# Performance work log

Hardware: AMD Instinct MI355X
Metric: run time of the kernel (lower is better)

## Reference

```python
"""Hybrid diffusion / flow-matching backbone trunk: DEPTH layers of parallel head groups.

Each layer: adaLN-modulated pre-RMSNorm -> ONE combined input projection whose columns are
partitioned among four head groups (A windowed GQA with sinks, B bidirectional Hyena order-2
long convolution, C bidirectional chunkwise mLSTM, D differential attention) -> concatenation
-> ONE output projection -> gated residual; then adaLN-modulated pre-RMSNorm -> expert-choice
routed SwiGLU experts -> gated residual. Context tokens form an un-noised prefix passing through
the same weights (modulated by c_ctx, reading only context); latent tokens read context + latent.

Inputs: x (BATCH, SEQ, D_MODEL), c (BATCH, D_MODEL), ctx (BATCH, CTX_LEN, D_MODEL), c_ctx (D_MODEL,),
plus per-layer weights stacked on a leading DEPTH axis. Output: (BATCH, SEQ, D_MODEL).
"""
import math
import jax
import jax.numpy as jnp
from jax import lax
import numpy as np

D_MODEL = 1024
BATCH = 16
SEQ = 4096
DEPTH = 4

CTX_LEN = 256
GRID_W = 64
D_MIX = D_MODEL
GROUP_W = D_MIX // 4
H_A = 4
HKV_A = 2
G_A = H_A // HKV_A
DH_A = GROUP_W // H_A
WINDOW = 128
BLK = 128
HY_W = GROUP_W
HY_ORDER = 2
HY_SHORT = 3
HY_BANDS = 16
HY_EMB = 1 + 2 * HY_BANDS
HY_HID = 64
HY_TARGET = 1e-2
HY_FAST = 0.3
HY_SLOW = 1.5
H_C = 4
DH_C = GROUP_W // H_C
CHUNK_C = 64
H_D = 4
DH_D = GROUP_W // (2 * H_D)
N_EXPERTS = 16
EC_CAPACITY = 2
D_EXPERT = D_MODEL
ROPE_BASE = 10000.0
EPS = 1e-6
NEG = -1e30
IN_SPLITS = (H_A * DH_A, HKV_A * DH_A, HKV_A * DH_A,
             3 * HY_W,
             H_C * DH_C, H_C * DH_C, H_C * DH_C, H_C * DH_C,
             4 * H_C,
             2 * H_D * DH_D, 2 * H_D * DH_D, 2 * H_D * DH_D)
IN_WIDTH = sum(IN_SPLITS)


def _rms(x, g):
    xf = x.astype(jnp.float32)
    y = xf * lax.rsqrt(jnp.mean(xf * xf, axis=-1, keepdims=True) + EPS)
    return y.astype(x.dtype) * g.astype(x.dtype)


def _split_cols(p):
    return jnp.split(p, np.cumsum(IN_SPLITS)[:-1].tolist(), axis=-1)


def _axial_tables(T, dh):
    rows = T // GRID_W
    r = jnp.broadcast_to(jnp.arange(rows, dtype=jnp.float32)[:, None], (rows, GRID_W)).reshape(T)
    col = jnp.broadcast_to(jnp.arange(GRID_W, dtype=jnp.float32)[None, :], (rows, GRID_W)).reshape(T)
    nf = dh // 4
    inv = ROPE_BASE ** (-jnp.arange(nf, dtype=jnp.float32) / nf)
    ang = jnp.stack([r[:, None] * inv, col[:, None] * inv], axis=1)
    return jnp.cos(ang), jnp.sin(ang)


def _rope2d(x, cos, sin):
    nf = x.shape[-1] // 4
    xr = x.reshape(*x.shape[:-1], 2, 2, nf)
    bshape = (x.shape[1],) + (1,) * (x.ndim - 3) + (2, nf)
    c = cos.reshape(bshape).astype(x.dtype)
    s = sin.reshape(bshape).astype(x.dtype)
    a, b = xr[..., 0, :], xr[..., 1, :]
    return jnp.stack([a * c - b * s, b * c + a * s], axis=-2).reshape(x.shape)


def _sink_softmax(s, sink):
    m = jnp.maximum(jnp.max(s, axis=-1, keepdims=True), sink)
    p = jnp.exp(s - m)
    return p / (jnp.sum(p, axis=-1, keepdims=True) + jnp.exp(sink - m))


def _window_gqa(qc, kc, vc, ql, kl, vl, q_gain, k_gain, sink, cos, sin, ctx_out):
    B, T = ql.shape[:2]
    S = kc.shape[1]
    nb = T // BLK
    scale = DH_A ** -0.5
    sink_hg = sink.astype(jnp.float32).reshape(HKV_A, G_A, 1, 1)
    kc = _rms(kc.reshape(B, S, HKV_A, DH_A), k_gain)
    vc = vc.reshape(B, S, HKV_A, DH_A)
    ql = _rope2d(_rms(ql.reshape(B, T, H_A, DH_A), q_gain), cos, sin)
    kl = _rope2d(_rms(kl.reshape(B, T, HKV_A, DH_A), k_gain), cos, sin)
    qb = ql.reshape(B, nb, BLK, HKV_A, G_A, DH_A)

    def windows(t):
        tp = jnp.pad(t, ((0, 0), (BLK, BLK), (0, 0), (0, 0))).reshape(B, nb + 2, BLK, HKV_A, DH_A)
        return jnp.concatenate([tp[:, :-2], tp[:, 1:-1], tp[:, 2:]], axis=2)

    kw = windows(kl)
    vw = windows(vl.reshape(B, T, HKV_A, DH_A))
    kpos = jnp.arange(-BLK, T + BLK).reshape(nb + 2, BLK)
    kpos = jnp.concatenate([kpos[:-2], kpos[1:-1], kpos[2:]], axis=1)
    qpos = jnp.arange(T).reshape(nb, BLK)
    valid = ((jnp.abs(qpos[:, :, None] - kpos[:, None, :]) <= WINDOW)
             & (kpos >= 0)[:, None, :] & (kpos < T)[:, None, :])
    s_loc = jnp.einsum('bnqhgd,bnkhd->bnhgqk', qb, kw).astype(jnp.float32) * scale
    s_loc = jnp.where(valid[None, :, None, None], s_loc, NEG)
    s_ctx = jnp.einsum('bnqhgd,bkhd->bnhgqk', qb, kc).astype(jnp.float32) * scale
    p = _sink_softmax(jnp.concatenate([s_loc, s_ctx], axis=-1), sink_hg).astype(vl.dtype)
    nk = 3 * BLK
    ol = (jnp.einsum('bnhgqk,bnkhd->bnqhgd', p[..., :nk], vw)
          + jnp.einsum('bnhgqk,bkhd->bnqhgd', p[..., nk:], vc)).reshape(B, T, H_A * DH_A)
    oc = None
    if ctx_out:
        qcg = _rms(qc.reshape(B, S, H_A, DH_A), q_gain).reshape(B, S, HKV_A, G_A, DH_A)
        sc = jnp.einsum('bqhgd,bkhd->bhgqk', qcg, kc).astype(jnp.float32) * scale
        pc = _sink_softmax(sc, sink_hg).astype(vc.dtype)
        oc = jnp.einsum('bhgqk,bkhd->bqhgd', pc, vc).reshape(B, S, H_A * DH_A)
    return oc, ol


def _hyena_spectra(L, fw1, fb1, freq, fw2, fb2, fw3):
    f32 = jnp.float32
    t = jnp.linspace(0.0, 1.0, L, dtype=f32)[:, None]
    w = 2.0 * math.pi * jnp.arange(L, dtype=f32)[:, None] / L
    bands = jnp.linspace(1e-4, HY_BANDS - 1, HY_BANDS, dtype=f32)
    z = jnp.concatenate([t, jnp.cos(bands * w), -jnp.sin(bands * w)], axis=-1)
    fr = freq.astype(f32)
    h = jnp.sin(fr * (z @ fw1.astype(f32) + fb1.astype(f32)))
    h = jnp.sin(fr * (h @ fw2.astype(f32) + fb2.astype(f32)))
    h = (h @ fw3.astype(f32)).reshape(L, 2, HY_ORDER, HY_W)
    deltas = jnp.abs(jnp.linspace(math.log(HY_TARGET) / HY_SLOW, math.log(HY_TARGET) / HY_FAST, HY_W, dtype=f32))
    h = h * jnp.exp(-t * deltas)[:, None, None, :]
    two_sided = jnp.concatenate([h[:, 0], jnp.zeros((1, HY_ORDER, HY_W), f32), jnp.flip(h[1:, 1], axis=0)], axis=0)
    two_sided = two_sided * lax.rsqrt(jnp.sum(two_sided * two_sided, axis=0, keepdims=True) + EPS)
    return jnp.fft.rfft(two_sided, axis=0)


def _fftconv(z, spec, bias):
    L = z.shape[1]
    zf = z.astype(jnp.float32)
    y = jnp.fft.irfft(jnp.fft.rfft(zf, n=2 * L, axis=1) * spec, n=2 * L, axis=1)[:, :L]
    return (y + zf * bias.astype(jnp.float32)).astype(z.dtype)


def _hyena_mixer(uc, ul, conv_w, fw1, fb1, freq, fw2, fb2, fw3, bias, ctx_out):
    def run(u):
        L = u.shape[1]
        up = jnp.pad(u, ((0, 0), (1, 1), (0, 0)))
        u = conv_w[0] * up[:, 0:L] + conv_w[1] * up[:, 1:L + 1] + conv_w[2] * up[:, 2:L + 2]
        v, x1, x2 = jnp.split(u, 3, axis=-1)
        spec = _hyena_spectra(L, fw1, fb1, freq, fw2, fb2, fw3)
        z = v
        for n, gate in enumerate((x1, x2)):
            z = gate * _fftconv(z, spec[:, n], bias[n])
        return z
    return (run(uc) if ctx_out else None), run(ul)


def _mlstm_scan(q, k, v, ig, lf, state, emit):
    B, H, T, d = q.shape
    nc = T // CHUNK_C

    def chunks(t):
        return jnp.moveaxis(t.reshape(B, H, nc, CHUNK_C, *t.shape[3:]), 2, 0)

    tril = jnp.tril(jnp.ones((CHUNK_C, CHUNK_C), dtype=bool))

    def step(carry, xs):
        C, n, m = carry
        qc, kc, vc, ic, fc = xs
        b = jnp.cumsum(fc, axis=-1)
        g_end = b[..., -1:] - b + ic
        m_new = jnp.maximum(b[..., -1] + m, jnp.max(g_end, axis=-1))
        w_prev = jnp.exp(b[..., -1] + m - m_new)
        w_tok = jnp.exp(g_end - m_new[..., None])
        C_new = w_prev[..., None, None] * C + jnp.einsum('bhs,bhse,bhsk->bhek', w_tok, vc, kc)
        n_new = w_prev[..., None] * n + jnp.einsum('bhs,bhsk->bhk', w_tok, kc)
        if not emit:
            return (C_new, n_new, m_new), None
        logw = jnp.where(tril, b[..., :, None] - b[..., None, :] + ic[..., None, :], NEG)
        inter = b + m[..., None]
        m_t = jnp.maximum(inter, jnp.max(logw, axis=-1))
        w_in = jnp.exp(inter - m_t)
        s = jnp.einsum('bhtk,bhsk->bhts', qc, kc) * jnp.exp(logw - m_t[..., None])
        num = w_in[..., None] * jnp.einsum('bhek,bhtk->bhte', C, qc) + jnp.einsum('bhts,bhse->bhte', s, vc)
        den = w_in * jnp.einsum('bhk,bhtk->bht', n, qc) + jnp.sum(s, axis=-1)
        h = num / jnp.maximum(jnp.abs(den), jnp.exp(-m_t))[..., None]
        return (C_new, n_new, m_new), h

    carry, hs = lax.scan(step, state, tuple(chunks(t) for t in (q, k, v, ig, lf)))
    if not emit:
        return None, carry
    return jnp.moveaxis(hs, 0, 2).reshape(B, H, T, d), carry


def _mlstm_mixer(pc, pl, b_gate, norm_gain, ctx_out):
    f32 = jnp.float32

    def prep(q, k, v, g):
        B, L = q.shape[:2]

        def heads(t):
            return jnp.swapaxes(t.reshape(B, L, H_C, DH_C), 1, 2).astype(f32)

        gates = jnp.moveaxis(g.reshape(B, L, 4, H_C).astype(f32) + b_gate.astype(f32), 1, -1)
        return heads(q), heads(k) * DH_C ** -0.5, heads(v), gates

    qc, kc, vc, oc_pre, gc = pc
    ql, kl, vl, ol_pre, gl = pl
    Qc, Kc, Vc, Gc = prep(qc, kc, vc, gc)
    Ql, Kl, Vl, Gl = prep(ql, kl, vl, gl)
    B = ql.shape[0]
    s0 = (jnp.zeros((B, H_C, DH_C, DH_C), f32), jnp.zeros((B, H_C, DH_C), f32), jnp.zeros((B, H_C), f32))
    lsig = jax.nn.log_sigmoid

    def flip(t):
        return jnp.flip(t, axis=2)

    hcf, sf = _mlstm_scan(Qc, Kc, Vc, Gc[:, 0], lsig(Gc[:, 2]), s0, ctx_out)
    hlf, _ = _mlstm_scan(Ql, Kl, Vl, Gl[:, 0], lsig(Gl[:, 2]), sf, True)
    hcb, sb = _mlstm_scan(flip(Qc), flip(Kc), flip(Vc), flip(Gc[:, 1]), flip(lsig(Gc[:, 3])), s0, ctx_out)
    hlb, _ = _mlstm_scan(flip(Ql), flip(Kl), flip(Vl), flip(Gl[:, 1]), flip(lsig(Gl[:, 3])), sb, True)

    def out(h, o_pre):
        B_, L = o_pre.shape[:2]
        h = jnp.swapaxes(h, 1, 2)
        o = jax.nn.sigmoid(o_pre.reshape(B_, L, H_C, DH_C).astype(f32))
        return (o * _rms(h, norm_gain)).astype(o_pre.dtype).reshape(B_, L, H_C * DH_C)

    yl = out(hlf + flip(hlb), ol_pre)
    yc = out(hcf + flip(hcb), oc_pre) if ctx_out else None
    return yc, yl


def _diff_attn(qc, kc, vc, ql, kl, vl, q_gain, k_gain, lq1, lk1, lq2, lk2, sub_gain, lam_init, cos, sin, ctx_out):
    B, T = ql.shape[:2]
    S = kc.shape[1]
    nb = T // BLK
    scale = DH_D ** -0.5
    f32 = jnp.float32
    lam = (jnp.exp(jnp.sum(lq1.astype(f32) * lk1.astype(f32)))
           - jnp.exp(jnp.sum(lq2.astype(f32) * lk2.astype(f32))) + lam_init)
    kc = _rms(kc.reshape(B, S, H_D, 2, DH_D), k_gain)
    vc = vc.reshape(B, S, H_D, 2 * DH_D)
    ql = _rope2d(_rms(ql.reshape(B, T, H_D, 2, DH_D), q_gain), cos, sin)
    kl = _rope2d(_rms(kl.reshape(B, T, H_D, 2, DH_D), k_gain), cos, sin)
    k_all = jnp.concatenate([kl, kc], axis=1)
    v_all = jnp.concatenate([vl.reshape(B, T, H_D, 2 * DH_D), vc], axis=1)

    def attend(q, k, v):
        s = jnp.einsum('bqhcd,bkhcd->bhcqk', q, k).astype(f32) * scale
        p = jax.nn.softmax(s, axis=-1)
        a = (p[:, :, 0] - lam * p[:, :, 1]).astype(v.dtype)
        return jnp.einsum('bhqk,bkhe->bqhe', a, v)

    def post(o):
        return (_rms(o, sub_gain) * (1.0 - lam_init)).reshape(*o.shape[:2], H_D * 2 * DH_D)

    qb = jnp.moveaxis(ql.reshape(B, nb, BLK, H_D, 2, DH_D), 1, 0)
    ol = lax.map(lambda q: attend(q, k_all, v_all), qb)
    ol = post(jnp.moveaxis(ol, 0, 1).reshape(B, T, H_D, 2 * DH_D))
    oc = post(attend(_rms(qc.reshape(B, S, H_D, 2, DH_D), q_gain), kc, vc)) if ctx_out else None
    return oc, ol


def _expert_choice_ffn(h, w_router, w_g, w_u, w_d):
    B, T, D = h.shape
    cap = (EC_CAPACITY * T) // N_EXPERTS
    aff = jax.nn.softmax((h @ w_router).astype(jnp.float32), axis=-1)
    gate, idx = lax.top_k(jnp.swapaxes(aff, 1, 2), cap)
    bidx = jnp.arange(B)[:, None, None]
    xe = h[bidx, idx]
    a = jnp.einsum('becd,edf->becf', xe, w_g)
    u = jnp.einsum('becd,edf->becf', xe, w_u)
    y = jnp.einsum('becf,efd->becd', jax.nn.silu(a) * u, w_d) * gate[..., None].astype(h.dtype)
    return jnp.zeros_like(h).at[bidx, idx].add(y)


def setup_inputs(seed: int = 0) -> dict:
    key = jax.random.key(seed)
    ks = iter(list(jax.random.split(key, 48)))
    f32 = jnp.float32

    def nrm(shape, s):
        return jax.random.normal(next(ks), shape, f32) * s

    def gain(shape):
        return 1.0 + nrm(shape, 0.05)

    L, D = DEPTH, D_MODEL
    b_gate = jnp.concatenate([nrm((L, 2, H_C), 0.1),
                              jnp.linspace(3.0, 6.0, H_C, dtype=f32) + nrm((L, 2, H_C), 0.1)], axis=1)
    return {
        'x': nrm((BATCH, SEQ, D), 1.0),
        'c': nrm((BATCH, D), 1.0),
        'ctx': nrm((BATCH, CTX_LEN, D), 1.0),
        'c_ctx': nrm((D,), 1.0),
        'w_ada': nrm((L, D, 6 * D), 0.5 * D ** -0.5),
        'b_ada': nrm((L, 6 * D), 0.02),
        'norm1_g': gain((L, D)),
        'norm2_g': gain((L, D)),
        'w_in': nrm((L, D, IN_WIDTH), D ** -0.5),
        'b_gate': b_gate,
        'a_qnorm': gain((L, DH_A)),
        'a_knorm': gain((L, DH_A)),
        'a_sink': nrm((L, H_A), 0.5),
        'hy_conv': nrm((L, HY_SHORT, 3 * HY_W), HY_SHORT ** -0.5),
        'hy_fw1': nrm((L, HY_EMB, HY_HID), HY_EMB ** -0.5),
        'hy_fb1': nrm((L, HY_HID), 0.02),
        'hy_freq': gain((L, HY_HID)),
        'hy_fw2': nrm((L, HY_HID, HY_HID), HY_HID ** -0.5),
        'hy_fb2': nrm((L, HY_HID), 0.02),
        'hy_fw3': nrm((L, HY_HID, 2 * HY_ORDER * HY_W), HY_HID ** -0.5),
        'hy_bias': nrm((L, HY_ORDER, HY_W), 0.5),
        'ml_norm': gain((L, DH_C)),
        'd_qnorm': gain((L, DH_D)),
        'd_knorm': gain((L, DH_D)),
        'd_lq1': nrm((L, DH_D), 0.1),
        'd_lk1': nrm((L, DH_D), 0.1),
        'd_lq2': nrm((L, DH_D), 0.1),
        'd_lk2': nrm((L, DH_D), 0.1),
        'd_subnorm': gain((L, 2 * DH_D)),
        'w_out': nrm((L, D_MIX, D), D_MIX ** -0.5),
        'w_router': nrm((L, D, N_EXPERTS), D ** -0.5),
        'w_e_gate': nrm((L, N_EXPERTS, D, D_EXPERT), D ** -0.5),
        'w_e_up': nrm((L, N_EXPERTS, D, D_EXPERT), D ** -0.5),
        'w_e_down': nrm((L, N_EXPERTS, D_EXPERT, D), D_EXPERT ** -0.5),
    }


def reference(x, c, ctx, c_ctx, w_ada, b_ada, norm1_g, norm2_g, w_in, b_gate,
              a_qnorm, a_knorm, a_sink,
              hy_conv, hy_fw1, hy_fb1, hy_freq, hy_fw2, hy_fb2, hy_fw3, hy_bias,
              ml_norm, d_qnorm, d_knorm, d_lq1, d_lk1, d_lq2, d_lk2, d_subnorm,
              w_out, w_router, w_e_gate, w_e_up, w_e_down):
    T = x.shape[1]
    cos_a, sin_a = _axial_tables(T, DH_A)
    cos_d, sin_d = _axial_tables(T, DH_D)
    silu_c = jax.nn.silu(c)
    silu_cc = jax.nn.silu(c_ctx)
    for l in range(DEPTH):
        last = l == DEPTH - 1
        ctx_out = not last
        lam_init = 0.8 - 0.6 * math.exp(-0.3 * l)
        mod_l = (silu_c @ w_ada[l] + b_ada[l])[:, None, :]
        mod_c = (silu_cc @ w_ada[l] + b_ada[l])[None, None, :]
        sh1l, sc1l, gt1l, sh2l, sc2l, gt2l = jnp.split(mod_l, 6, axis=-1)
        sh1c, sc1c, gt1c, sh2c, sc2c, gt2c = jnp.split(mod_c, 6, axis=-1)

        hl = _rms(x, norm1_g[l]) * (1.0 + sc1l) + sh1l
        hc = _rms(ctx, norm1_g[l]) * (1.0 + sc1c) + sh1c
        pl = _split_cols(hl @ w_in[l])
        pc = _split_cols(hc @ w_in[l])
        ya_c, ya_l = _window_gqa(pc[0], pc[1], pc[2], pl[0], pl[1], pl[2],
                                 a_qnorm[l], a_knorm[l], a_sink[l], cos_a, sin_a, ctx_out)
        yb_c, yb_l = _hyena_mixer(pc[3], pl[3], hy_conv[l], hy_fw1[l], hy_fb1[l], hy_freq[l],
                                  hy_fw2[l], hy_fb2[l], hy_fw3[l], hy_bias[l], ctx_out)
        yc_c, yc_l = _mlstm_mixer(pc[4:9], pl[4:9], b_gate[l], ml_norm[l], ctx_out)
        yd_c, yd_l = _diff_attn(pc[9], pc[10], pc[11], pl[9], pl[10], pl[11],
                                d_qnorm[l], d_knorm[l], d_lq1[l], d_lk1[l], d_lq2[l], d_lk2[l],
                                d_subnorm[l], lam_init, cos_d, sin_d, ctx_out)
        x = x + gt1l * (jnp.concatenate([ya_l, yb_l, yc_l, yd_l], axis=-1) @ w_out[l])

        x = x + gt2l * _expert_choice_ffn(_rms(x, norm2_g[l]) * (1.0 + sc2l) + sh2l,
                                          w_router[l], w_e_gate[l], w_e_up[l], w_e_down[l])
        if ctx_out:
            ctx = ctx + gt1c * (jnp.concatenate([ya_c, yb_c, yc_c, yd_c], axis=-1) @ w_out[l])
            ctx = ctx + gt2c * _expert_choice_ffn(_rms(ctx, norm2_g[l]) * (1.0 + sc2c) + sh2c,
                                                  w_router[l], w_e_gate[l], w_e_up[l], w_e_down[l])
    return x
```

## Files before the change

kernel.hip:

```cpp
#define DUPMASK 0
#include <hip/hip_runtime.h>
#include <stdint.h>
#include <stdio.h>

typedef unsigned short bf16_t;
typedef short bf16x8 __attribute__((ext_vector_type(8)));
typedef short s16x4 __attribute__((ext_vector_type(4)));
typedef float f32x4 __attribute__((ext_vector_type(4)));
typedef float f32x16 __attribute__((ext_vector_type(16)));
typedef unsigned u32x4 __attribute__((ext_vector_type(4)));
typedef unsigned u32x2 __attribute__((ext_vector_type(2)));
#define LAS __attribute__((address_space(3)))

#define NB 16
#define TL 4096
#define TCX 256
#define DM 1024
#define NROWL 65536
#define NROWC 4096
#define NROW 69632
#define PW 2304
#define INW 3088
#define NEXP 16
#define CAPL 512
#define CAPC 32
#define SLOTS_E 8704
#define NSLOT 139264
#define DEPTH 4
#define NTHR 512
#define LDS_BYTES 155648
#define EPSF 1e-6f
#define LOG2E 1.4426950408889634f

constexpr size_t al256(size_t x) { return (x + 255) & ~size_t(255); }
constexpr size_t WS_BAR   = 0;
constexpr size_t WS_MOD   = al256(WS_BAR + 16384);
constexpr size_t MOD_BYTES = al256((size_t)17 * 6144 * 4);
constexpr size_t WS_HID2L = al256(WS_MOD + 2 * MOD_BYTES);
constexpr size_t WS_HID2C = al256(WS_HID2L + (size_t)4096 * 64 * 4);
constexpr size_t WS_GATES = al256(WS_HID2C + (size_t)256 * 64 * 4);
constexpr size_t WS_AFF   = al256(WS_GATES + (size_t)NROW * 16 * 4);
constexpr size_t WS_SROW  = al256(WS_AFF + (size_t)NROW * 16 * 4);
constexpr size_t WS_SGATE = al256(WS_SROW + (size_t)NSLOT * 4);
constexpr size_t WS_INV   = al256(WS_SGATE + (size_t)NSLOT * 4);
constexpr size_t WS_MLS   = al256(WS_INV + (size_t)NROW * 16 * 4);
constexpr size_t WS_FBUF  = al256(WS_MLS + (size_t)128 * 68 * 4 * 4);
constexpr size_t WS_CTX   = al256(WS_FBUF + (size_t)256 * 8256 * 2);
constexpr size_t WS_U     = al256(WS_CTX + (size_t)NROWC * DM * 4);
constexpr size_t WS_WOUT  = al256(WS_U + (size_t)(NROW + 3072) * DM * 2);
constexpr size_t WS_WGU   = al256(WS_WOUT + (size_t)DM * DM * 2);
constexpr size_t WS_WD    = al256(WS_WGU + (size_t)NEXP * 2048 * DM * 2);
constexpr size_t WS_P     = al256(WS_WD + (size_t)NEXP * DM * DM * 2);
constexpr size_t WS_UT    = al256(WS_P + (size_t)NROW * PW * 2);
constexpr size_t WS_XE    = al256(WS_UT + (size_t)768 * NROW * 2);
constexpr size_t WS_END   = al256(WS_XE + (size_t)NSLOT * DM * 2);
constexpr size_t WS_HID   = WS_P;
constexpr size_t WS_MLA   = WS_XE;
constexpr size_t WS_MLN   = al256(WS_MLA + (size_t)128 * 68 * 4096 * 2);
constexpr size_t WS_YT    = al256(WS_MLN + (size_t)128 * 68 * 64 * 4);
static_assert(WS_YT + (size_t)256 * NROW * 2 <= WS_END, "alias overflow");
static_assert((size_t)NSLOT * DM * 2 <= (size_t)NROW * PW * 2, "hid alias overflow");

struct Params {
    const float* in[34];
    float* out;
    unsigned char* ws;
};
enum { I_X = 0, I_C, I_CTX, I_CCTX, I_WADA, I_BADA, I_N1G, I_N2G, I_WIN, I_BGATE, I_AQN, I_AKN, I_ASINK, I_HYCONV, I_FW1, I_FB1, I_FREQ, I_FW2, I_FB2, I_FW3,
       I_HYBIAS, I_MLNORM, I_DQN, I_DKN, I_LQ1, I_LK1, I_LQ2, I_LK2, I_DSUB, I_WOUT, I_WROUTER, I_WEG, I_WEU, I_WED };

__device__ __forceinline__ int my_tid() { int t = threadIdx.x; asm volatile("" : "+v"(t)); return t; }
#define GAS __attribute__((address_space(1)))
__device__ __forceinline__ unsigned char* launder_ws(unsigned char* q) { GAS unsigned char* g = (GAS unsigned char*)q; asm volatile("" : "+s"(g)); return (unsigned char*)g; }
#define CAS __attribute__((address_space(4)))
__device__ __forceinline__ const float* pin_ptr(int i) { const CAS char* ka = (const CAS char*)__builtin_amdgcn_kernarg_segment_ptr(); asm volatile("" : "+s"(ka));
    const GAS float* g = *(const GAS float* const CAS*)(ka + 8 * i); return (const float*)g; }
#define PIN(i) pin_ptr(i)
#define POUT() ((float*)pin_ptr(34))
__device__ __forceinline__ float bf2f(bf16_t v) { return __uint_as_float((unsigned)v << 16); }
__device__ __forceinline__ bf16_t f2bf(float f) { unsigned u = __float_as_uint(f); u += 0x7fffu + ((u >> 16) & 1u); return (bf16_t)(u >> 16); }
__device__ __forceinline__ unsigned pack_bf16(float lo, float hi) { return (unsigned)f2bf(lo) | ((unsigned)f2bf(hi) << 16); }
__device__ __forceinline__ float bflo(unsigned w) { return __uint_as_float(w << 16); }
__device__ __forceinline__ float bfhi(unsigned w) { return __uint_as_float(w & 0xffff0000u); }
__device__ __forceinline__ float wave_sum(float v) {
#pragma unroll
    for (int o = 32; o >= 1; o >>= 1) v += __shfl_xor(v, o);
    return v;
}
__device__ __forceinline__ float wave_max(float v) {
#pragma unroll
    for (int o = 32; o >= 1; o >>= 1) v = fmaxf(v, __shfl_xor(v, o));
    return v;
}
__device__ __forceinline__ float fast_exp2(float x) { return __builtin_amdgcn_exp2f(x); }
__device__ __forceinline__ float log_sigmoid(float x) { return fminf(x, 0.f) - log1pf(expf(-fabsf(x))); }

#define XB_TMO      128
#define XB_XCNT(j)  (256  + 64 * (j))
#define XB_XSUB(j)  (1280 + 64 * (j))
#define XB_XGEN(j)  (2304 + 64 * (j))
#define XB_TOP      3328
#define XB_TOPGEN   3392
#define XCD_BAR_WORDS 3456
#define XB_SPIN_CAP (1u << 22)

__device__ __forceinline__ unsigned xb_ld(unsigned* p)              { return __hip_atomic_load(p, __ATOMIC_RELAXED, __HIP_MEMORY_SCOPE_AGENT); }
__device__ __forceinline__ unsigned xb_add(unsigned* p, unsigned v) { return __hip_atomic_fetch_add(p, v, __ATOMIC_RELAXED, __HIP_MEMORY_SCOPE_AGENT); }
__device__ __forceinline__ unsigned xb_xcc_id() { return (unsigned)__builtin_amdgcn_s_getreg((3 << 11) | 20) & 0xFu; }
#define XB_SPIN(cond, bar) do { unsigned _sp = 0; while (cond) { __builtin_amdgcn_s_sleep(1); \
    if ((++_sp & 255u) == 0u) { if (xb_ld(&(bar)[XB_TMO])) break; if (_sp > XB_SPIN_CAP) { atomicAdd(&(bar)[XB_TMO], 1u); break; } } } } while (0)

struct XcdBarrier { unsigned* bar; unsigned x; volatile LAS unsigned* st; };

__device__ __forceinline__ XcdBarrier xcd_barrier_post(unsigned* bar, volatile LAS unsigned* st) {
    XcdBarrier b; b.bar = bar; b.x = xb_xcc_id(); b.st = st;
    if (threadIdx.x == 0) (void)xb_add(&bar[XB_XCNT(b.x)], 1u);
    return b;
}
__device__ __forceinline__ void xcd_barrier_complete(unsigned* bar, unsigned x, unsigned& nloc, unsigned& nx) {
    const unsigned G = gridDim.x * gridDim.y * gridDim.z;
    unsigned sum, cnt, mine, sp = 0u;
    for (;;) {
        sum = 0u; cnt = 0u; mine = 0u;
#pragma unroll
        for (unsigned j = 0; j < 16; ++j) { const unsigned c = xb_ld(&bar[XB_XCNT(j)]); sum += c; cnt += (c > 0u) ? 1u : 0u; mine = (j == x) ? c : mine; }
        if (sum == G) break;
        __builtin_amdgcn_s_sleep(1);
        if ((++sp & 255u) == 0u) { if (xb_ld(&bar[XB_TMO])) break; if (sp > XB_SPIN_CAP) { atomicAdd(&bar[XB_TMO], 1u); break; } }
    }
    nloc = mine > 0u ? mine : 1u; nx = cnt > 0u ? cnt : 1u;
}
__device__ __forceinline__ void xcd_barrier(const XcdBarrier& b) {
    asm volatile("s_waitcnt vmcnt(0)" ::: "memory");
    __syncthreads();
    if (threadIdx.x == 0) {
        unsigned* bar = b.bar;
        __builtin_amdgcn_s_waitcnt(0);
        unsigned nloc = b.st[0], nx = b.st[1];
        if (nloc == 0u) { xcd_barrier_complete(bar, b.x, nloc, nx); b.st[0] = nloc; b.st[1] = nx; }
        const unsigned old = xb_add(&bar[XB_XSUB(b.x)], 1u);
        const unsigned gen = old / nloc;
        if (old + 1u == (gen + 1u) * nloc) {
            __builtin_amdgcn_fence(__ATOMIC_RELEASE, "agent");
            asm volatile("s_waitcnt vmcnt(0)" ::: "memory");
            const unsigned og = xb_add(&bar[XB_TOP], 1u);
            const unsigned tg = og / nx;
            if (og + 1u == (tg + 1u) * nx) xb_add(&bar[XB_TOPGEN], 1u);
            else XB_SPIN(xb_ld(&bar[XB_TOPGEN]) == tg, bar);
            __builtin_amdgcn_fence(__ATOMIC_ACQUIRE, "agent");
            xb_add(&bar[XB_XGEN(b.x)], 1u);
            asm volatile("s_waitcnt vmcnt(0)" ::: "memory");
        } else {
            XB_SPIN(xb_ld(&bar[XB_XGEN(b.x)]) == gen, bar);
            __builtin_amdgcn_fence(__ATOMIC_ACQUIRE, "agent");
            asm volatile("s_waitcnt vmcnt(0)" ::: "memory");
        }
    }
    __syncthreads();
}

namespace pg8 {
constexpr int BM = 256, BK = 64, HALF = 128, HTB = HALF * BK * 2, STAGE_BYTES = 8 * HTB, NXCD = 8, WGM = 8;
__host__ __device__ __forceinline__ int lds_byte(int r, int c) { const int st = (r >> 4) * 2 + (c >> 5), rr = r & 15, cc = c & 31, ob = rr * 64 + cc * 2; return st * 1024 + (ob ^ (((ob >> 9) & 1) << 5)); }
__host__ __device__ __forceinline__ void stage_rc(int b, int& R, int& C) { const int st = b / 1024, sb = b % 1024, swz = sb ^ (((sb >> 9) & 1) << 5); R = (st >> 1) * 16 + swz / 64; C = (st & 1) * 32 + (swz % 64) / 2; }
__host__ __device__ __forceinline__ int perm32(int rho) { const int n = rho >> 4, i = rho & 15; return 8 * (i >> 2) + 4 * n + (i & 3); }
struct Unit { int pm, pn; };
struct Gemm { const bf16_t* A; const bf16_t* Bt; int M, N, K; };
__device__ __forceinline__ unsigned cvt_pk_bf16(float lo, float hi) { unsigned r; asm volatile("v_cvt_pk_bf16_f32 %0, %1, %2" : "=v"(r) : "v"(lo), "v"(hi)); return r; }

__device__ __forceinline__ void static_unit(int L, int nM, int nN, int& pm, int& pn) {
    const int nwg = nM * nN; int wgid = L;
    { const int q = nwg / NXCD, r = nwg % NXCD, xcd = wgid % NXCD, off = wgid / NXCD; wgid = (xcd < r ? xcd * (q + 1) : r * (q + 1) + (xcd - r) * q) + off; }
    const int nig = WGM * nN, gid = wgid / nig, fm = gid * WGM, gsz = (nM - fm) < WGM ? (nM - fm) : WGM;
    pm = fm + ((wgid % nig) % gsz); pn = (wgid % nig) / gsz;
}

template <class Epi, class Sched>
__device__ __forceinline__ void gemm_phase(LAS unsigned char* lds, const Gemm g, const Sched& S, const Epi& E) {
    const int tid = my_tid(), wid = __builtin_amdgcn_readfirstlane(tid >> 6), lane = tid & 63, wr = wid >> 2, wc = wid & 3, fr = lane & 15, fq = lane >> 4;
    const int K = g.K, nt = K / BK;
    unsigned voffA[2], voffB[2];
#pragma unroll
    for (int i = 0; i < 2; ++i) { int R, C; stage_rc(tid * 16 + i * 8192, R, C); const int Rb = Epi::PERM ? ((R & ~31) + perm32(R & 31)) : R;
        voffA[i] = (unsigned)(R * K + C) * 2u; voffB[i] = (unsigned)(Rb * K + C) * 2u; }
    const size_t kstep = (size_t)(BK * 2);
    const size_t hstep = (size_t)HALF * K * 2;
    const size_t tstep = 2 * hstep;
    const unsigned ldsw = (unsigned)wid * 1024u;
    const int aoff = lds_byte(wr * 64 + fr, fq * 8), boff = lds_byte(wc * 32 + fr, fq * 8);
#define PG8_SA(b, h) (((b) * 2 + (h)) * HTB)
#define PG8_SB(b, h) ((4 + (b) * 2 + (h)) * HTB)
#define PG8_STAGE(bufoff, gbase, voff) do { _Pragma("unroll") for (int _i = 0; _i < 2; ++_i) \
        __builtin_amdgcn_global_load_lds((const unsigned*)((const char*)(gbase) + (voff)[_i]), (LAS unsigned*)(lds + (bufoff) + ldsw + _i * 8192), 16, 0, 0); } while (0)
#define PG8_LDA(dst, b, h) do { _Pragma("unroll") for (int m = 0; m < 4; ++m) _Pragma("unroll") for (int k = 0; k < 2; ++k) dst[m][k] = *(const LAS bf16x8*)(lds + PG8_SA(b, h) + aoff + m * 2048 + k * 1024); } while (0)
#define PG8_LDB(dst, b, h) do { _Pragma("unroll") for (int n = 0; n < 2; ++n) _Pragma("unroll") for (int k = 0; k < 2; ++k) dst[n][k] = *(const LAS bf16x8*)(lds + PG8_SB(b, h) + boff + n * 2048 + k * 1024); } while (0)
#define PG8_MMA(ai, bj, At, Bt) do { __builtin_amdgcn_s_setprio(1); _Pragma("unroll") for (int m = 0; m < 4; ++m) _Pragma("unroll") for (int n = 0; n < 2; ++n) _Pragma("unroll") for (int k = 0; k < 2; ++k) \
        acc[ai][bj][m][n] = __builtin_amdgcn_mfma_f32_16x16x32_bf16(Bt[n][k], At[m][k], acc[ai][bj][m][n], 0, 0, 0); __builtin_amdgcn_s_setprio(0); } while (0)
#define PG8_WAIT_V(n) asm volatile("s_waitcnt vmcnt(" #n ")" ::: "memory")
#define PG8_WAIT_L(n) asm volatile("s_waitcnt lgkmcnt(" #n ")" ::: "memory")
#define PG8_BAR __builtin_amdgcn_s_barrier()
#define PG8_SCHED __builtin_amdgcn_sched_barrier(0)
    Unit cur, nxt; int ui = 0;
    if (!S.next(0, cur)) return;
    f32x4 acc[2][2][4][2];
#pragma unroll
    for (int a = 0; a < 2; ++a)
#pragma unroll
        for (int b = 0; b < 2; ++b)
#pragma unroll
            for (int m = 0; m < 4; ++m)
#pragma unroll
                for (int n = 0; n < 2; ++n) acc[a][b][m][n] = (f32x4){0.f, 0.f, 0.f, 0.f};
    bf16x8 At[4][2], B0[2][2], B1[2][2];
    const char* cA = (const char*)g.A + (size_t)cur.pm * tstep; const char* cB = (const char*)g.Bt + (size_t)cur.pn * tstep;
    PG8_STAGE(PG8_SB(0, 0), cB, voffB); PG8_STAGE(PG8_SA(0, 0), cA, voffA); PG8_STAGE(PG8_SB(0, 1), cB + hstep, voffB); PG8_STAGE(PG8_SA(0, 1), cA + hstep, voffA);
    if (wr == 1) PG8_BAR;
    PG8_WAIT_V(4); PG8_BAR;
    PG8_STAGE(PG8_SB(1, 0), cB + kstep, voffB); PG8_STAGE(PG8_SA(1, 0), cA + kstep, voffA); PG8_STAGE(PG8_SB(1, 1), cB + hstep + kstep, voffB);
    PG8_WAIT_V(6); PG8_BAR;
    for (;;) {
        const bool has_next = S.next(ui + 1, nxt);
        const char* nA = has_next ? (const char*)g.A + (size_t)nxt.pm * tstep : cA; const char* nB = has_next ? (const char*)g.Bt + (size_t)nxt.pn * tstep : cB;
        for (int t = 0; t < nt; t += 2) {
            const bool last = (t == nt - 2);
            const char* a1 = cA + (size_t)(t + 1) * kstep;
            const char* a2 = last ? nA : cA + (size_t)(t + 2) * kstep; const char* b2 = last ? nB : cB + (size_t)(t + 2) * kstep;
            const char* a3 = a2 + kstep; const char* b3 = b2 + kstep;
            PG8_LDB(B0, 0, 0); PG8_SCHED; PG8_LDA(At, 0, 0); PG8_STAGE(PG8_SA(1, 1), a1 + hstep, voffA);
            PG8_WAIT_L(8); PG8_BAR; PG8_WAIT_L(0); PG8_MMA(0, 0, At, B0); PG8_BAR; PG8_SCHED;
            PG8_LDB(B1, 0, 1); PG8_STAGE(PG8_SB(0, 0), b2, voffB);
            PG8_BAR; PG8_WAIT_L(0); PG8_MMA(0, 1, At, B1); PG8_BAR;
            PG8_LDA(At, 0, 1); PG8_STAGE(PG8_SA(0, 0), a2, voffA);
            PG8_BAR; PG8_WAIT_L(0); PG8_MMA(1, 0, At, B0); PG8_BAR; PG8_SCHED;
            PG8_STAGE(PG8_SB(0, 1), b2 + hstep, voffB);
            PG8_WAIT_V(6); PG8_BAR; PG8_MMA(1, 1, At, B1); PG8_BAR;
            PG8_LDB(B0, 1, 0); PG8_SCHED; PG8_LDA(At, 1, 0); PG8_STAGE(PG8_SA(0, 1), a2 + hstep, voffA);
            PG8_WAIT_L(8); PG8_BAR; PG8_WAIT_L(0); PG8_MMA(0, 0, At, B0); PG8_BAR; PG8_SCHED;
            PG8_LDB(B1, 1, 1); PG8_STAGE(PG8_SB(1, 0), b3, voffB);
            PG8_BAR; PG8_WAIT_L(0); PG8_MMA(0, 1, At, B1); PG8_BAR;
            PG8_LDA(At, 1, 1); PG8_STAGE(PG8_SA(1, 0), a3, voffA);
            PG8_BAR; PG8_WAIT_L(0); PG8_MMA(1, 0, At, B0); PG8_BAR; PG8_SCHED;
            PG8_STAGE(PG8_SB(1, 1), b3 + hstep, voffB);
            PG8_WAIT_V(6); PG8_BAR; PG8_MMA(1, 1, At, B1); PG8_BAR;
        }
        E(acc, cur, wr, wc, fr, fq);
        if (!has_next) break;
#pragma unroll
        for (int a = 0; a < 2; ++a)
#pragma unroll
            for (int b = 0; b < 2; ++b)
#pragma unroll
                for (int m = 0; m < 4; ++m)
#pragma unroll
                    for (int n = 0; n < 2; ++n) acc[a][b][m][n] = (f32x4){0.f, 0.f, 0.f, 0.f};
        cur = nxt; cA = nA; cB = nB; ++ui;
    }
    PG8_WAIT_V(0);
    if (wr == 0) PG8_BAR;
    PG8_BAR;
#undef PG8_SA
#undef PG8_SB
#undef PG8_STAGE
#undef PG8_LDA
#undef PG8_LDB
#undef PG8_MMA
#undef PG8_WAIT_V
#undef PG8_WAIT_L
#undef PG8_BAR
#undef PG8_SCHED
}
template <class Epi, class Sched>
__device__ __forceinline__ void gemm_phase_gather(LAS unsigned char* lds, const Gemm g, const Sched& S, const Epi& E, const int* __restrict__ srow) {
    const int tid = my_tid(), wid = __builtin_amdgcn_readfirstlane(tid >> 6), lane = tid & 63, wr = wid >> 2, wc = wid & 3, fr = lane & 15, fq = lane >> 4;
    const int K = g.K, nt = K / BK;
    unsigned voffB[2];
#pragma unroll
    for (int i = 0; i < 2; ++i) { int R, C; stage_rc(tid * 16 + i * 8192, R, C); const int Rb = Epi::PERM ? ((R & ~31) + perm32(R & 31)) : R;
        voffB[i] = (unsigned)(Rb * K + C) * 2u; }
    unsigned gcur[2][2], gnxt[2][2];
#define PG8_LOADG(dst, u) do { const int _t = my_tid(); _Pragma("unroll") for (int _i = 0; _i < 2; ++_i) { int _R, _C; stage_rc(_t * 16 + _i * 8192, _R, _C); _Pragma("unroll") for (int _h = 0; _h < 2; ++_h) \
        dst[_h][_i] = (unsigned)srow[(u).pm * 256 + 128 * _h + _R] * (unsigned)(K * 2) + (unsigned)_C * 2u; } } while (0)
#define PG8_STAGEG(bufoff, gofs, kbyte) do { _Pragma("unroll") for (int _i = 0; _i < 2; ++_i) \
        __builtin_amdgcn_global_load_lds((const unsigned*)((const char*)g.A + (gofs)[_i] + (kbyte)), (LAS unsigned*)(lds + (bufoff) + ldsw + _i * 8192), 16, 0, 0); } while (0)
    const size_t kstep = (size_t)(BK * 2);
    const size_t hstep = (size_t)HALF * K * 2;
    const size_t tstep = 2 * hstep;
    const unsigned ldsw = (unsigned)wid * 1024u;
    const int aoff = lds_byte(wr * 64 + fr, fq * 8), boff = lds_byte(wc * 32 + fr, fq * 8);
#define PG8_SA(b, h) (((b) * 2 + (h)) * HTB)
#define PG8_SB(b, h) ((4 + (b) * 2 + (h)) * HTB)
#define PG8_STAGE(bufoff, gbase, voff) do { _Pragma("unroll") for (int _i = 0; _i < 2; ++_i) \
        __builtin_amdgcn_global_load_lds((const unsigned*)((const char*)(gbase) + (voff)[_i]), (LAS unsigned*)(lds + (bufoff) + ldsw + _i * 8192), 16, 0, 0); } while (0)
#define PG8_LDA(dst, b, h) do { _Pragma("unroll") for (int m = 0; m < 4; ++m) _Pragma("unroll") for (int k = 0; k < 2; ++k) dst[m][k] = *(const LAS bf16x8*)(lds + PG8_SA(b, h) + aoff + m * 2048 + k * 1024); } while (0)
#define PG8_LDB(dst, b, h) do { _Pragma("unroll") for (int n = 0; n < 2; ++n) _Pragma("unroll") for (int k = 0; k < 2; ++k) dst[n][k] = *(const LAS bf16x8*)(lds + PG8_SB(b, h) + boff + n * 2048 + k * 1024); } while (0)
#define PG8_MMA(ai, bj, At, Bt) do { __builtin_amdgcn_s_setprio(1); _Pragma("unroll") for (int m = 0; m < 4; ++m) _Pragma("unroll") for (int n = 0; n < 2; ++n) _Pragma("unroll") for (int k = 0; k < 2; ++k) \
        acc[ai][bj][m][n] = __builtin_amdgcn_mfma_f32_16x16x32_bf16(Bt[n][k], At[m][k], acc[ai][bj][m][n], 0, 0, 0); __builtin_amdgcn_s_setprio(0); } while (0)
#define PG8_WAIT_V(n) asm volatile("s_waitcnt vmcnt(" #n ")" ::: "memory")
#define PG8_WAIT_L(n) asm volatile("s_waitcnt lgkmcnt(" #n ")" ::: "memory")
#define PG8_BAR __builtin_amdgcn_s_barrier()
#define PG8_SCHED __builtin_amdgcn_sched_barrier(0)
    Unit cur, nxt; int ui = 0;
    if (!S.next(0, cur)) return;
    f32x4 acc[2][2][4][2];
#pragma unroll
    for (int a = 0; a < 2; ++a)
#pragma unroll
        for (int b = 0; b < 2; ++b)
#pragma unroll
            for (int m = 0; m < 4; ++m)
#pragma unroll
                for (int n = 0; n < 2; ++n) acc[a][b][m][n] = (f32x4){0.f, 0.f, 0.f, 0.f};
    bf16x8 At[4][2], B0[2][2], B1[2][2];
    const char* cB = (const char*)g.Bt + (size_t)cur.pn * tstep;
    PG8_LOADG(gcur, cur);
    PG8_STAGE(PG8_SB(0, 0), cB, voffB); PG8_STAGEG(PG8_SA(0, 0), gcur[0], 0); PG8_STAGE(PG8_SB(0, 1), cB + hstep, voffB); PG8_STAGEG(PG8_SA(0, 1), gcur[1], 0);
    if (wr == 1) PG8_BAR;
    PG8_WAIT_V(4); PG8_BAR;
    PG8_STAGE(PG8_SB(1, 0), cB + kstep, voffB); PG8_STAGEG(PG8_SA(1, 0), gcur[0], kstep); PG8_STAGE(PG8_SB(1, 1), cB + hstep + kstep, voffB);
    PG8_WAIT_V(6); PG8_BAR;
    for (;;) {
        const bool has_next = S.next(ui + 1, nxt);
        const char* nB = has_next ? (const char*)g.Bt + (size_t)nxt.pn * tstep : cB;
        if (has_next) PG8_LOADG(gnxt, nxt); else { gnxt[0][0] = gcur[0][0]; gnxt[0][1] = gcur[0][1]; gnxt[1][0] = gcur[1][0]; gnxt[1][1] = gcur[1][1]; }
        for (int t = 0; t < nt; t += 2) {
            const bool last = (t == nt - 2);
            const size_t k1 = (size_t)(t + 1) * kstep, k2 = last ? 0 : (size_t)(t + 2) * kstep, k3 = k2 + kstep;
            const char* b2 = last ? nB : cB + (size_t)(t + 2) * kstep; const char* b3 = b2 + kstep;
            unsigned g0[2], g1[2];
            g0[0] = last ? gnxt[0][0] : gcur[0][0]; g0[1] = last ? gnxt[0][1] : gcur[0][1]; g1[0] = last ? gnxt[1][0] : gcur[1][0]; g1[1] = last ? gnxt[1][1] : gcur[1][1];
            PG8_LDB(B0, 0, 0); PG8_SCHED; PG8_LDA(At, 0, 0); PG8_STAGEG(PG8_SA(1, 1), gcur[1], k1);
            PG8_WAIT_L(8); PG8_BAR; PG8_WAIT_L(0); PG8_MMA(0, 0, At, B0); PG8_BAR; PG8_SCHED;
            PG8_LDB(B1, 0, 1); PG8_STAGE(PG8_SB(0, 0), b2, voffB);
            PG8_BAR; PG8_WAIT_L(0); PG8_MMA(0, 1, At, B1); PG8_BAR;
            PG8_LDA(At, 0, 1); PG8_STAGEG(PG8_SA(0, 0), g0, k2);
            PG8_BAR; PG8_WAIT_L(0); PG8_MMA(1, 0, At, B0); PG8_BAR; PG8_SCHED;
            PG8_STAGE(PG8_SB(0, 1), b2 + hstep, voffB);
            PG8_WAIT_V(6); PG8_BAR; PG8_MMA(1, 1, At, B1); PG8_BAR;
            PG8_LDB(B0, 1, 0); PG8_SCHED; PG8_LDA(At, 1, 0); PG8_STAGEG(PG8_SA(0, 1), g1, k2);
            PG8_WAIT_L(8); PG8_BAR; PG8_WAIT_L(0); PG8_MMA(0, 0, At, B0); PG8_BAR; PG8_SCHED;
            PG8_LDB(B1, 1, 1); PG8_STAGE(PG8_SB(1, 0), b3, voffB);
            PG8_BAR; PG8_WAIT_L(0); PG8_MMA(0, 1, At, B1); PG8_BAR;
            PG8_LDA(At, 1, 1); PG8_STAGEG(PG8_SA(1, 0), g0, k3);
            PG8_BAR; PG8_WAIT_L(0); PG8_MMA(1, 0, At, B0); PG8_BAR; PG8_SCHED;
            PG8_STAGE(PG8_SB(1, 1), b3 + hstep, voffB);
            PG8_WAIT_V(6); PG8_BAR; PG8_MMA(1, 1, At, B1); PG8_BAR;
        }
        E(acc, cur, wr, wc, fr, fq);
        if (!has_next) break;
#pragma unroll
        for (int a = 0; a < 2; ++a)
#pragma unroll
            for (int b = 0; b < 2; ++b)
#pragma unroll
                for (int m = 0; m < 4; ++m)
#pragma unroll
                    for (int n = 0; n < 2; ++n) acc[a][b][m][n] = (f32x4){0.f, 0.f, 0.f, 0.f};
        cur = nxt; cB = nB; ++ui;
        gcur[0][0] = gnxt[0][0]; gcur[0][1] = gnxt[0][1]; gcur[1][0] = gnxt[1][0]; gcur[1][1] = gnxt[1][1];
    }
    PG8_WAIT_V(0);
    if (wr == 0) PG8_BAR;
    PG8_BAR;
#undef PG8_LOADG
#undef PG8_STAGEG
#undef PG8_SA
#undef PG8_SB
#undef PG8_STAGE
#undef PG8_LDA
#undef PG8_LDB
#undef PG8_MMA
#undef PG8_WAIT_V
#undef PG8_WAIT_L
#undef PG8_BAR
#undef PG8_SCHED
}
}
using pg8::Unit;
struct InProjOrder { int G, c;
    __device__ __forceinline__ bool next(int i, Unit& u) const {
        const int L = i * G + c; if (L >= 3264) return false;
        int pm, pn;
        if (L < 2448) { pg8::static_unit(L, 272, 9, pm, pn); u.pm = pm; u.pn = 272 + pn; }
        else { pg8::static_unit(L - 2448, 3, 272, pm, pn); u.pm = 281 + pm; u.pn = pn; }
        return true; } };
struct OutProjOrder { int G, c;
    __device__ __forceinline__ bool next(int i, Unit& u) const {
        const int L = i * G + c; if (L >= 1088) return false;
        pg8::static_unit(L, 272, 4, u.pm, u.pn); return true; } };
struct GateUpOrder { int G, c;
    __device__ __forceinline__ bool next(int i, Unit& u) const {
        const int L = i * G + c; if (L >= 4352) return false;
        const int e = L / 272; int pm, pn; pg8::static_unit(L - e * 272, 34, 8, pm, pn); u.pm = e * 34 + pm; u.pn = e * 8 + pn; return true; } };
struct DownOrder { int G, c;
    __device__ __forceinline__ bool next(int i, Unit& u) const {
        const int L = i * G + c; if (L >= 2176) return false;
        const int e = L / 136; int pm, pn; pg8::static_unit(L - e * 136, 34, 4, pm, pn); u.pm = e * 34 + pm; u.pn = e * 4 + pn; return true; } };

struct EpiInProj { static constexpr bool PERM = true; bf16_t* P; bf16_t* UT;
    __device__ __forceinline__ void operator()(const f32x4 (&acc)[2][2][4][2], const Unit& u, int wr, int wc, int fr, int fq) const {
        bf16_t* base; int ldc, rt, ct;
        if (u.pn >= 272) { base = P; ldc = PW; rt = u.pm; ct = u.pn - 272; } else { base = UT; ldc = NROW; rt = u.pm - 281; ct = u.pn; }
        const int row0 = rt * 256 + wr * 64 + fr, col0 = ct * 256 + wc * 32 + 8 * fq;
#pragma unroll
        for (int ai = 0; ai < 2; ++ai)
#pragma unroll
            for (int m = 0; m < 4; ++m) { bf16_t* rowp = base + (size_t)(row0 + ai * 128 + m * 16) * ldc + col0;
#pragma unroll
                for (int bj = 0; bj < 2; ++bj) { const f32x4 v0 = acc[ai][bj][m][0], v1 = acc[ai][bj][m][1];
                    u32x4 w; w.x = pg8::cvt_pk_bf16(v0[0], v0[1]); w.y = pg8::cvt_pk_bf16(v0[2], v0[3]); w.z = pg8::cvt_pk_bf16(v1[0], v1[1]); w.w = pg8::cvt_pk_bf16(v1[2], v1[3]);
                    *(u32x4*)(rowp + bj * 128) = w; } }
    } };
__device__ __forceinline__ float silu_mul(float g, float u) { return g * u * __builtin_amdgcn_rcpf(1.0f + fast_exp2(-g * LOG2E)); }
struct EpiGU { static constexpr bool PERM = true; bf16_t* HID;
    __device__ __forceinline__ void operator()(const f32x4 (&acc)[2][2][4][2], const Unit& u, int wr, int wc, int fr, int fq) const {
        const int row0 = u.pm * 256 + wr * 64 + fr, col0 = (u.pn & 7) * 128 + wc * 32 + 8 * fq;
#pragma unroll
        for (int ai = 0; ai < 2; ++ai)
#pragma unroll
            for (int m = 0; m < 4; ++m) { bf16_t* rowp = HID + (size_t)(row0 + ai * 128 + m * 16) * DM + col0;
                const f32x4 g0 = acc[ai][0][m][0], g1 = acc[ai][0][m][1], u0 = acc[ai][1][m][0], u1 = acc[ai][1][m][1];
                u32x4 w; w.x = pg8::cvt_pk_bf16(silu_mul(g0[0], u0[0]), silu_mul(g0[1], u0[1])); w.y = pg8::cvt_pk_bf16(silu_mul(g0[2], u0[2]), silu_mul(g0[3], u0[3]));
                w.z = pg8::cvt_pk_bf16(silu_mul(g1[0], u1[0]), silu_mul(g1[1], u1[1])); w.w = pg8::cvt_pk_bf16(silu_mul(g1[2], u1[2]), silu_mul(g1[3], u1[3]));
                *(u32x4*)rowp = w; }
    } };
struct EpiDown { static constexpr bool PERM = true; bf16_t* Y; const float* sgate;
    __device__ __forceinline__ void operator()(const f32x4 (&acc)[2][2][4][2], const Unit& u, int wr, int wc, int fr, int fq) const {
        const int row0 = u.pm * 256 + wr * 64 + fr, col0 = (u.pn & 3) * 256 + wc * 32 + 8 * fq;
#pragma unroll
        for (int ai = 0; ai < 2; ++ai)
#pragma unroll
            for (int m = 0; m < 4; ++m) { const int r = row0 + ai * 128 + m * 16; const float gt = sgate[r]; bf16_t* rowp = Y + (size_t)r * DM + col0;
#pragma unroll
                for (int bj = 0; bj < 2; ++bj) { const f32x4 v0 = acc[ai][bj][m][0] * gt, v1 = acc[ai][bj][m][1] * gt;
                    u32x4 w; w.x = pg8::cvt_pk_bf16(v0[0], v0[1]); w.y = pg8::cvt_pk_bf16(v0[2], v0[3]); w.z = pg8::cvt_pk_bf16(v1[0], v1[1]); w.w = pg8::cvt_pk_bf16(v1[2], v1[3]);
                    *(u32x4*)(rowp + bj * 128) = w; } }
    } };
struct EpiOut { static constexpr bool PERM = false; const float* srcL; const float* srcC; float* dstL; float* dstC; const float* MOD;
    __device__ __forceinline__ void operator()(const f32x4 (&acc)[2][2][4][2], const Unit& u, int wr, int wc, int fr, int fq) const {
        const float* src; float* dst; const float* gt; int rbase;
        if (u.pm < 256) { src = srcL; dst = dstL; rbase = u.pm * 256; gt = MOD + (size_t)(u.pm >> 4) * 6144 + 2048; }
        else { src = srcC; dst = dstC; rbase = (u.pm - 256) * 256; gt = MOD + (size_t)16 * 6144 + 2048; }
        const int row0 = rbase + wr * 64 + fr, col0 = u.pn * 256 + wc * 32 + 4 * fq;
        f32x4 gv[2][2];
#pragma unroll
        for (int bj = 0; bj < 2; ++bj)
#pragma unroll
            for (int n = 0; n < 2; ++n) gv[bj][n] = *(const f32x4*)(gt + col0 + bj * 128 + n * 16);
#pragma unroll
        for (int ai = 0; ai < 2; ++ai)
#pragma unroll
            for (int m = 0; m < 4; ++m) { const size_t off = (size_t)(row0 + ai * 128 + m * 16) * DM + col0;
#pragma unroll
                for (int bj = 0; bj < 2; ++bj)
#pragma unroll
                    for (int n = 0; n < 2; ++n) { const f32x4 s = *(const f32x4*)(src + off + bj * 128 + n * 16);
                        *(f32x4*)(dst + off + bj * 128 + n * 16) = s + gv[bj][n] * acc[ai][bj][m][n]; } }
    } };

__device__ __forceinline__ f32x16 mma32(const bf16_t* A, int lda, const bf16_t* Bt, int ldb, int K, f32x16 acc, int lane) {
    const int r = lane & 31, h = lane >> 5;
    const bf16_t* ap = A + r * lda + 8 * h; const bf16_t* bp = Bt + r * ldb + 8 * h;
    for (int k = 0; k < K; k += 16) {
        const bf16x8 a = *(const bf16x8*)(ap + k); const bf16x8 b = *(const bf16x8*)(bp + k);
        acc = __builtin_amdgcn_mfma_f32_32x32x16_bf16(a, b, acc, 0, 0, 0);
    }
    return acc;
}
#define CROW(reg, lane) (((reg) & 3) + 8 * ((reg) >> 2) + 4 * ((lane) >> 5))
typedef short v4i16_t __attribute__((ext_vector_type(4)));
__device__ __forceinline__ s16x4 tr_read(const LAS unsigned char* ptr) { return __builtin_bit_cast(s16x4, __builtin_amdgcn_ds_read_tr16_b64_v4i16((LAS v4i16_t*)ptr)); }
__device__ __forceinline__ void transpose_tile(unsigned char* smem, const float* __restrict__ src, int src_ld, int src_col0, int k0, bf16_t* __restrict__ dst, int n0) {
    float* tile = (float*)smem;
    const int t = my_tid();
#pragma unroll
    for (int p = 0; p < 2; ++p) {
        const int j = (t >> 4) + 32 * p;
        const float4 v = *(const float4*)(src + (size_t)(k0 + j) * src_ld + src_col0 + (t & 15) * 4);
        float* d = tile + j * 65 + (t & 15) * 4; d[0] = v.x; d[1] = v.y; d[2] = v.z; d[3] = v.w;
    }
    __syncthreads();
    { const int i = t >> 3, kc = (t & 7) * 8;
      u32x4 w;
      w.x = pack_bf16(tile[(kc + 0) * 65 + i], tile[(kc + 1) * 65 + i]); w.y = pack_bf16(tile[(kc + 2) * 65 + i], tile[(kc + 3) * 65 + i]);
      w.z = pack_bf16(tile[(kc + 4) * 65 + i], tile[(kc + 5) * 65 + i]); w.w = pack_bf16(tile[(kc + 6) * 65 + i], tile[(kc + 7) * 65 + i]);
      *(u32x4*)(dst + (size_t)(n0 + i) * DM + k0 + kc) = w; }
    __syncthreads();
}

template <int PART>
__device__ __forceinline__ void phase_W(const Params& p, int l, unsigned char* smem) {
    unsigned char* ws = launder_ws(p.ws);
    const int tid = my_tid(), G = gridDim.x, bid = blockIdx.x;
    if (PART == 0) { int4* inv4 = (int4*)(ws + WS_INV); const int n4 = NROW * 16 / 4;
      for (int i = bid * NTHR + tid; i < n4; i += G * NTHR) inv4[i] = make_int4(-1, -1, -1, -1); }
    const float* w_in = PIN(I_WIN) + (size_t)l * DM * INW;
    const float* w_out = PIN(I_WOUT) + (size_t)l * DM * DM;
    const float* weg = PIN(I_WEG) + (size_t)l * NEXP * DM * DM;
    const float* weu = PIN(I_WEU) + (size_t)l * NEXP * DM * DM;
    const float* wed = PIN(I_WED) + (size_t)l * NEXP * DM * DM;
    bf16_t* WinT = (bf16_t*)(ws + WS_U) + (size_t)NROW * DM;
    bf16_t* WoutT = (bf16_t*)(ws + WS_WOUT);
    bf16_t* WguT = (bf16_t*)(ws + WS_WGU);
    bf16_t* WdT = (bf16_t*)(ws + WS_WD);
    const int N_IN = 768, N_OUT = 256, N_GU = 8192, N_D = 4096, N_ADA = 96, N_HID = 544;
    const int NCVT = N_IN + N_OUT + N_GU + N_D;
    const int total = (PART == 2) ? (N_ADA + N_HID) : (PART == 1 ? NCVT : NCVT + N_ADA + N_HID);
    for (int it = bid; it < total; it += G) {
        int x = (PART == 2) ? it + NCVT : it;
        if (x < N_IN) { const int nt = x >> 4, kt = x & 15, n0 = nt * 64;
            int sc; if (n0 < 512) sc = n0; else if (n0 < 1536) sc = n0 + 768; else if (n0 < 2304) sc = n0 + 784; else sc = n0 - 1792;
            transpose_tile(smem, w_in, INW, sc, kt * 64, WinT, n0); continue; }
        x -= N_IN;
        if (x < N_OUT) { const int nt = x >> 4, kt = x & 15; transpose_tile(smem, w_out, DM, nt * 64, kt * 64, WoutT, nt * 64); continue; }
        x -= N_OUT;
        if (x < N_GU) { const int e = x >> 9, r = x & 511, nt = r >> 4, kt = r & 15, n0 = nt * 64;
            const int j = n0 >> 8, rr = n0 & 255;
            const float* src = (rr < 128 ? weg : weu) + (size_t)e * DM * DM;
            const int sc = j * 128 + (rr & 127);
            transpose_tile(smem, src, DM, sc, kt * 64, WguT + (size_t)e * 2048 * DM, n0); continue; }
        x -= N_GU;
        if (x < N_D) { const int e = x >> 8, r = x & 255, nt = r >> 4, kt = r & 15;
            transpose_tile(smem, wed + (size_t)e * DM * DM, DM, nt * 64, kt * 64, WdT + (size_t)e * DM * DM, nt * 64); continue; }
        x -= N_D;
        if (x < N_ADA) {
            const int n0 = x * 64;
            float* sv = (float*)smem;
            float* red = sv + 17 * 1024;
            const float* c = PIN(I_C); const float* cc = PIN(I_CCTX);
            for (int idx = tid; idx < 17 * 1024; idx += NTHR) { const int r = idx >> 10, k = idx & 1023; const float v = r < 16 ? c[r * 1024 + k] : cc[k]; sv[idx] = v / (1.0f + expf(-v)); }
            __syncthreads();
            const int w = tid >> 6, lane = tid & 63;
            float acc[17];
#pragma unroll
            for (int r = 0; r < 17; ++r) acc[r] = 0.f;
            const float* wa = PIN(I_WADA) + (size_t)l * DM * 6144 + n0 + lane;
#pragma unroll 2
            for (int k = 128 * w; k < 128 * w + 128; ++k) { const float wv = wa[(size_t)k * 6144];
#pragma unroll
                for (int r = 0; r < 17; ++r) acc[r] += sv[r * 1024 + k] * wv; }
#pragma unroll
            for (int r = 0; r < 17; ++r) red[(w * 17 + r) * 64 + lane] = acc[r];
            __syncthreads();
            float* MOD = (float*)(ws + WS_MOD + (size_t)(l & 1) * MOD_BYTES); const float* ba = PIN(I_BADA) + (size_t)l * 6144;
            for (int idx = tid; idx < 17 * 64; idx += NTHR) { const int r = idx >> 6, j = idx & 63; float s = ba[n0 + j];
#pragma unroll
                for (int ww = 0; ww < 8; ++ww) s += red[(ww * 17 + r) * 64 + j];
                MOD[(size_t)r * 6144 + n0 + j] = s; }
            __syncthreads();
            continue; }
        x -= N_ADA;
        {
            const bool isc = x >= 512; const int L = isc ? 256 : 4096; const int lagbase = (isc ? x - 512 : x) * 8;
            float* zf = (float*)smem;
            float* h1s = zf + 8 * 36;
            const int li = tid >> 6, j = tid & 63, lag = lagbase + li;
            if (j < 33) { float v;
                if (j == 0) v = (float)lag / (float)(L - 1);
                else { const int bi = (j - 1) & 15; const float band = 1e-4f + (float)bi * ((15.0f - 1e-4f) / 15.0f); const float w = 6.283185307179586f * (float)lag / (float)L; const float a = band * w;
                       v = (j <= 16) ? cosf(a) : -sinf(a); }
                zf[li * 36 + j] = v; }
            __syncthreads();
            const float* fw1 = PIN(I_FW1) + (size_t)l * 33 * 64; const float* fb1 = PIN(I_FB1) + l * 64; const float* fr = PIN(I_FREQ) + l * 64;
            const float* fw2 = PIN(I_FW2) + (size_t)l * 64 * 64; const float* fb2 = PIN(I_FB2) + l * 64;
            float a = fb1[j];
#pragma unroll 3
            for (int i = 0; i < 33; ++i) a += zf[li * 36 + i] * fw1[i * 64 + j];
            h1s[li * 64 + j] = sinf(fr[j] * a);
            __syncthreads();
            float a2 = fb2[j];
#pragma unroll 4
            for (int i = 0; i < 64; ++i) a2 += h1s[li * 64 + i] * fw2[i * 64 + j];
            float* H2 = (float*)(ws + (isc ? WS_HID2C : WS_HID2L));
            H2[(size_t)lag * 64 + j] = sinf(fr[j] * a2);
            __syncthreads();
        }
    }
}

template <int WHICH>
__device__ __forceinline__ void phase_norm(const Params& p, int l, unsigned char* smem) {
    unsigned char* ws = launder_ws(p.ws);
    const int tid = my_tid(), lane = tid & 63, wave = tid >> 6;
    float* Wg = (float*)smem;
    for (int idx = tid; idx < 16384; idx += NTHR) { const int k = idx >> 4, j = idx & 15;
        Wg[j * 1024 + k] = (WHICH == 1) ? PIN(I_WIN)[(size_t)l * DM * INW + (size_t)k * INW + 2304 + j] : PIN(I_WROUTER)[(size_t)l * DM * 16 + k * 16 + j]; }
    __syncthreads();
    const float* gain = PIN(WHICH == 1 ? I_N1G : I_N2G) + (size_t)l * DM;
    const float* MOD = (const float*)(ws + WS_MOD + (size_t)(l & 1) * MOD_BYTES);
    bf16_t* U = (bf16_t*)(ws + WS_U);
    float* outv = (float*)(ws + (WHICH == 1 ? WS_GATES : WS_AFF));
    const float* xl = (WHICH == 1 && l == 0) ? PIN(I_X) : POUT();
    const float* xc = (WHICH == 1 && l == 0) ? PIN(I_CTX) : (const float*)(ws + WS_CTX);
    const int rstride = gridDim.x * 8;
    float4 cur[4];
    { const int row = blockIdx.x * 8 + wave; const float* src = row < NROWL ? xl + (size_t)row * DM : xc + (size_t)(row - NROWL) * DM;
#pragma unroll
      for (int i = 0; i < 4; ++i) cur[i] = *(const float4*)(src + 256 * i + 4 * lane); }
    for (int row = blockIdx.x * 8 + wave; row < NROW; row += rstride) {
        float4 nxt[4];
        { const int r2 = row + rstride < NROW ? row + rstride : row; const float* s2 = r2 < NROWL ? xl + (size_t)r2 * DM : xc + (size_t)(r2 - NROWL) * DM;
#pragma unroll
          for (int i = 0; i < 4; ++i) nxt[i] = *(const float4*)(s2 + 256 * i + 4 * lane); }
        const float* mod = MOD + (size_t)(row < NROWL ? (row >> 12) : 16) * 6144 + (WHICH == 1 ? 0 : 3072);
        float ss = 0.f;
#pragma unroll
        for (int i = 0; i < 4; ++i) ss += cur[i].x * cur[i].x + cur[i].y * cur[i].y + cur[i].z * cur[i].z + cur[i].w * cur[i].w;
        ss = wave_sum(ss);
        const float inv = rsqrtf(ss * (1.0f / 1024.0f) + EPSF);
        float part[16];
#pragma unroll
        for (int j = 0; j < 16; ++j) part[j] = 0.f;
#pragma unroll
        for (int i = 0; i < 4; ++i) { const int k = 256 * i + 4 * lane;
            const float4 v = cur[i];
            const float4 g = *(const float4*)(gain + k), sh = *(const float4*)(mod + k), sc = *(const float4*)(mod + 1024 + k);
            float4 h; h.x = v.x * inv * g.x * (1.f + sc.x) + sh.x; h.y = v.y * inv * g.y * (1.f + sc.y) + sh.y; h.z = v.z * inv * g.z * (1.f + sc.z) + sh.z; h.w = v.w * inv * g.w * (1.f + sc.w) + sh.w;
            u32x2 w; w.x = pack_bf16(h.x, h.y); w.y = pack_bf16(h.z, h.w);
            *(u32x2*)(U + (size_t)row * DM + k) = w;
#pragma unroll
            for (int j = 0; j < 16; ++j) { const float4 wv = *(const float4*)(Wg + j * 1024 + k); part[j] += h.x * wv.x + h.y * wv.y + h.z * wv.z + h.w * wv.w; }
            asm volatile("" ::: "memory"); }
#pragma unroll
        for (int i = 0; i < 4; ++i) cur[i] = nxt[i];
        float v8[8], v4[4], v2[2], v1;
        { const bool up = (lane & 32) != 0;
#pragma unroll
          for (int j = 0; j < 8; ++j) { const float send = up ? part[j] : part[8 + j], keep = up ? part[8 + j] : part[j]; v8[j] = keep + __shfl_xor(send, 32); } }
        { const bool up = (lane & 16) != 0;
#pragma unroll
          for (int j = 0; j < 4; ++j) { const float send = up ? v8[j] : v8[4 + j], keep = up ? v8[4 + j] : v8[j]; v4[j] = keep + __shfl_xor(send, 16); } }
        { const bool up = (lane & 8) != 0;
#pragma unroll
          for (int j = 0; j < 2; ++j) { const float send = up ? v4[j] : v4[2 + j], keep = up ? v4[2 + j] : v4[j]; v2[j] = keep + __shfl_xor(send, 8); } }
        { const bool up = (lane & 4) != 0; const float send = up ? v2[0] : v2[1], keep = up ? v2[1] : v2[0]; v1 = keep + __shfl_xor(send, 4); }
        v1 += __shfl_xor(v1, 2); v1 += __shfl_xor(v1, 1);
        const int jx = ((lane >> 5) & 1) * 8 + ((lane >> 4) & 1) * 4 + ((lane >> 3) & 1) * 2 + ((lane >> 2) & 1);
        float val = v1;
        if (WHICH == 2) { const float mx = wave_max(v1); const float e = expf(v1 - mx); const float sum = wave_sum(e) * 0.25f; val = e / sum; }
        if ((lane & 3) == 0) outv[(size_t)row * 16 + jx] = val;
    }
    __syncthreads();
}

__device__ __forceinline__ void phase_prep(const Params& p, int l, unsigned char* smem) {
    unsigned char* ws = launder_ws(p.ws);
    const int tid = my_tid(), lane = tid & 63, wave = tid >> 6;
    float2* ropeA = (float2*)smem;
    float2* ropeD = ropeA + 64 * 16;
    for (int idx = tid; idx < 64 * 16; idx += NTHR) { const int pos = idx >> 4, f = idx & 15; const float inv = powf(10000.0f, -(float)f / 16.0f); float s, c; sincosf((float)pos * inv, &s, &c); ropeA[idx] = make_float2(c, s); }
    for (int idx = tid; idx < 64 * 8; idx += NTHR) { const int pos = idx >> 3, f = idx & 7; const float inv = powf(10000.0f, -(float)f / 8.0f); float s, c; sincosf((float)pos * inv, &s, &c); ropeD[idx] = make_float2(c, s); }
    __syncthreads();
    bf16_t* P = (bf16_t*)(ws + WS_P);
    const float* aqn = PIN(I_AQN) + l * 64; const float* akn = PIN(I_AKN) + l * 64;
    const float* dqn = PIN(I_DQN) + l * 32; const float* dkn = PIN(I_DKN) + l * 32;
    const int rstride = gridDim.x * 8;
    const int vecA = min(lane >> 3, 5), chA = lane & 7, vecD = lane >> 2, chD = lane & 3;
    u32x4 rawA, rawD;
    { const int row = blockIdx.x * 8 + wave; const bf16_t* pr = P + (size_t)row * PW; rawA = *(const u32x4*)(pr + vecA * 64 + chA * 8); rawD = *(const u32x4*)(pr + 1536 + vecD * 32 + chD * 8); }
    for (int row = blockIdx.x * 8 + wave; row < NROW; row += rstride) {
        const bool lat = row < NROWL; const int t = row & 4095; const int prow = t >> 6, pcol = t & 63;
        bf16_t* pr = P + (size_t)row * PW;
        u32x4 nxtA, nxtD;
        { const int r2 = row + rstride < NROW ? row + rstride : row; const bf16_t* p2 = P + (size_t)r2 * PW; nxtA = *(const u32x4*)(p2 + vecA * 64 + chA * 8); nxtD = *(const u32x4*)(p2 + 1536 + vecD * 32 + chD * 8); }
        {
            const int vec = vecA, ch = chA; const bool act = lane < 48;
            bf16_t* ptr = pr + vec * 64 + ch * 8;
            const u32x4 raw = rawA;
            float x[8]; x[0] = bflo(raw.x); x[1] = bfhi(raw.x); x[2] = bflo(raw.y); x[3] = bfhi(raw.y); x[4] = bflo(raw.z); x[5] = bfhi(raw.z); x[6] = bflo(raw.w); x[7] = bfhi(raw.w);
            float ss = 0.f;
#pragma unroll
            for (int i = 0; i < 8; ++i) ss += x[i] * x[i];
            ss += __shfl_xor(ss, 1); ss += __shfl_xor(ss, 2); ss += __shfl_xor(ss, 4);
            const float inv = rsqrtf(ss * (1.0f / 64.0f) + EPSF);
            const float* gn = (vec < 4 ? aqn : akn) + ch * 8;
            const float qs = vec < 4 ? 0.125f * LOG2E : 1.0f;
            const int axis = ch >> 2, half = (ch >> 1) & 1; const int pos = axis == 0 ? prow : pcol;
            float o[8];
#pragma unroll
            for (int i = 0; i < 8; ++i) { const float y = x[i] * inv * gn[i]; const float pr2 = __shfl_xor(y, 2);
                if (lat) { const float2 cs = ropeA[pos * 16 + 8 * (ch & 1) + i]; o[i] = (half == 0 ? y * cs.x - pr2 * cs.y : y * cs.x + pr2 * cs.y) * qs; } else o[i] = y * qs; }
            if (act) { u32x4 w; w.x = pack_bf16(o[0], o[1]); w.y = pack_bf16(o[2], o[3]); w.z = pack_bf16(o[4], o[5]); w.w = pack_bf16(o[6], o[7]); *(u32x4*)ptr = w; }
        }
        {
            const int vec = vecD, ch = chD;
            bf16_t* ptr = pr + 1536 + vec * 32 + ch * 8;
            const u32x4 raw = rawD;
            float x[8]; x[0] = bflo(raw.x); x[1] = bfhi(raw.x); x[2] = bflo(raw.y); x[3] = bfhi(raw.y); x[4] = bflo(raw.z); x[5] = bfhi(raw.z); x[6] = bflo(raw.w); x[7] = bfhi(raw.w);
            float ss = 0.f;
#pragma unroll
            for (int i = 0; i < 8; ++i) ss += x[i] * x[i];
            ss += __shfl_xor(ss, 1); ss += __shfl_xor(ss, 2);
            const float inv = rsqrtf(ss * (1.0f / 32.0f) + EPSF);
            const float* gn = (vec < 8 ? dqn : dkn) + ch * 8;
            const float qs = vec < 8 ? 0.17677669529663687f * LOG2E : 1.0f;
            const int axis = ch >> 1, half = ch & 1; const int pos = axis == 0 ? prow : pcol;
            float o[8];
#pragma unroll
            for (int i = 0; i < 8; ++i) { const float y = x[i] * inv * gn[i]; const float pr2 = __shfl_xor(y, 1);
                if (lat) { const float2 cs = ropeD[pos * 8 + i]; o[i] = (half == 0 ? y * cs.x - pr2 * cs.y : y * cs.x + pr2 * cs.y) * qs; } else o[i] = y * qs; }
            u32x4 w; w.x = pack_bf16(o[0], o[1]); w.y = pack_bf16(o[2], o[3]); w.z = pack_bf16(o[4], o[5]); w.w = pack_bf16(o[6], o[7]); *(u32x4*)ptr = w;
        }
        rawA = nxtA; rawD = nxtD;
    }
    __syncthreads();
}
__device__ __forceinline__ int block_excl_scan(int v, int* sbuf  , int& total) {
    const int tid = my_tid(), lane = tid & 63, wave = tid >> 6;
    int inc = v;
#pragma unroll
    for (int o = 1; o < 64; o <<= 1) { const int n = __shfl_up(inc, o); if (lane >= o) inc += n; }
    __syncthreads();
    if (lane == 63) sbuf[wave] = inc;
    __syncthreads();
    int pre = 0, tot = 0;
#pragma unroll
    for (int w = 0; w < 8; ++w) { const int s = sbuf[w]; if (w < wave) pre += s; tot += s; }
    total = tot;
    return pre + inc - v;
}

__device__ __forceinline__ void phase_topk(const Params& p, unsigned char* smem) {
    unsigned char* ws = launder_ws(p.ws);
    const int tid = my_tid();
    unsigned* keys = (unsigned*)smem;
    int* hist = (int*)(keys + 4096);
    int* sb = hist + 256;
    int* ctl = sb + 16;
    const float* AFF = (const float*)(ws + WS_AFF);
    int* SROW = (int*)(ws + WS_SROW); float* SGATE = (float*)(ws + WS_SGATE); int* INV = (int*)(ws + WS_INV);
    for (int it = blockIdx.x; it < 512; it += gridDim.x) {
        const int kind = it >> 8, b = (it >> 4) & 15, e = it & 15;
        const int N = kind ? 256 : 4096, K = kind ? CAPC : CAPL;
        const int rowbase = kind ? NROWL + b * 256 : b * 4096;
        const int slotbase = e * SLOTS_E + (kind ? 8192 + b * CAPC : b * CAPL);
        for (int i = tid; i < N; i += NTHR) keys[i] = __float_as_uint(AFF[(size_t)(rowbase + i) * 16 + e]);
        unsigned prefix = 0, mask = 0; int need = K;
        for (int pass = 3; pass >= 0; --pass) {
            const int shift = 8 * pass;
            if (tid < 256) hist[tid] = 0;
            __syncthreads();
            for (int i = tid; i < N; i += NTHR) { const unsigned k = keys[i]; if ((k & mask) == prefix) atomicAdd(&hist[(k >> shift) & 255], 1); }
            __syncthreads();
            if (tid < 64) {
                const int b0 = 255 - 4 * tid; const int h0 = hist[b0], h1 = hist[b0 - 1], h2 = hist[b0 - 2], h3 = hist[b0 - 3];
                const int tot4 = h0 + h1 + h2 + h3; int inc = tot4;
#pragma unroll
                for (int o = 1; o < 64; o <<= 1) { const int n = __shfl_up(inc, o); if (tid >= o) inc += n; }
                const int exc = inc - tot4;
                const bool hit = (exc < need) && (inc >= need);
                if (hit) { int cum = exc, d = b0;
                    if (cum + h0 >= need) d = b0; else { cum += h0; if (cum + h1 >= need) d = b0 - 1; else { cum += h1; if (cum + h2 >= need) d = b0 - 2; else { cum += h2; d = b0 - 3; } } }
                    ctl[0] = d; ctl[1] = need - cum; } }
            __syncthreads();
            prefix |= (unsigned)ctl[0] << shift; mask |= 255u << shift; need = ctl[1];
            __syncthreads();
        }
        const unsigned T = prefix;
        int cg = 0, ce = 0; unsigned k8[8];
#pragma unroll
        for (int j = 0; j < 8; ++j) { const int i = tid * 8 + j; const unsigned k = (i < N) ? keys[i] : 0u; k8[j] = k; cg += (i < N && k > T) ? 1 : 0; ce += (i < N && k == T) ? 1 : 0; }
        int totg, tote;
        int pg = block_excl_scan(cg, sb, totg);
        int pe = block_excl_scan(ce, sb, tote);
#pragma unroll
        for (int j = 0; j < 8; ++j) { const int i = tid * 8 + j; if (i < N) { const unsigned k = k8[j]; int pos = -1;
                if (k > T) pos = pg++; else if (k == T) { if (pe < need) pos = totg + pe; ++pe; }
                if (pos >= 0) { const int s = slotbase + pos; const int row = rowbase + i; SROW[s] = row; SGATE[s] = __uint_as_float(k); INV[(size_t)row * 16 + e] = s; } } }
        __syncthreads();
    }
}

__device__ __forceinline__ void phase_gather(const Params& p) {
    unsigned char* ws = launder_ws(p.ws);
    const int lane = my_tid() & 63, wave = my_tid() >> 6;
    const int* SROW = (const int*)(ws + WS_SROW);
    const bf16_t* U = (const bf16_t*)(ws + WS_U); bf16_t* XE = (bf16_t*)(ws + WS_XE);
    for (int s = blockIdx.x * 8 + wave; s < NSLOT; s += gridDim.x * 8) {
        const int row = SROW[s];
        const u32x4* src = (const u32x4*)(U + (size_t)row * DM); u32x4* dst = (u32x4*)(XE + (size_t)s * DM);
        const u32x4 a = src[lane], b = src[64 + lane];
        dst[lane] = a; dst[64 + lane] = b;
    }
}

template <bool NEXT>
__device__ __forceinline__ void phase_combine(const Params& p, int l, unsigned char* smem) {
    unsigned char* ws = launder_ws(p.ws);
    const int tid = my_tid(), lane = tid & 63, wave = tid >> 6;
    int* INV = (int*)(ws + WS_INV);
    const bf16_t* YS = (const bf16_t*)(ws + WS_XE);
    const float* MODc = (const float*)(ws + WS_MOD + (size_t)(l & 1) * MOD_BYTES);
    const float* MODn = (const float*)(ws + WS_MOD + (size_t)((l + 1) & 1) * MOD_BYTES);
    float* Wg = (float*)smem;
    bf16_t* U = (bf16_t*)(ws + WS_U); float* GT = (float*)(ws + WS_GATES);
    const float* gain = PIN(I_N1G) + (size_t)(NEXT ? l + 1 : 0) * DM;
    if (NEXT) { for (int idx = tid; idx < 16384; idx += NTHR) { const int k = idx >> 4, j = idx & 15; Wg[j * 1024 + k] = PIN(I_WIN)[(size_t)(l + 1) * DM * INW + (size_t)k * INW + 2304 + j]; }
        __syncthreads(); }
    const int rstride = gridDim.x * 8;
    float* ctxres = (float*)(ws + WS_CTX); float* outp = POUT();
    int myinv; float4 xc4[4];
    { const int row = blockIdx.x * 8 + wave; myinv = INV[(size_t)row * 16 + (lane & 15)];
      const float* x = row < NROWL ? outp + (size_t)row * DM : ctxres + (size_t)(row - NROWL) * DM;
#pragma unroll
      for (int i = 0; i < 4; ++i) xc4[i] = *(const float4*)(x + 256 * i + 4 * lane); }
    for (int row = blockIdx.x * 8 + wave; row < NROW; row += rstride) {
        int ninv; float4 xn4[4];
        { const int r2 = row + rstride < NROW ? row + rstride : row; ninv = INV[(size_t)r2 * 16 + (lane & 15)];
          const float* x2 = r2 < NROWL ? outp + (size_t)r2 * DM : ctxres + (size_t)(r2 - NROWL) * DM;
#pragma unroll
          for (int i = 0; i < 4; ++i) xn4[i] = *(const float4*)(x2 + 256 * i + 4 * lane); }
        float acc[16];
#pragma unroll
        for (int j = 0; j < 16; ++j) acc[j] = 0.f;
        for (int e = 0; e < 16; ++e) { const int s = __shfl(myinv, e);
            if (s >= 0) {
#pragma unroll
                for (int i = 0; i < 4; ++i) { const u32x2 w = *(const u32x2*)(YS + (size_t)s * DM + 256 * i + 4 * lane);
                    acc[4 * i + 0] += bflo(w.x); acc[4 * i + 1] += bfhi(w.x); acc[4 * i + 2] += bflo(w.y); acc[4 * i + 3] += bfhi(w.y); } } }
        if (lane < 16) INV[(size_t)row * 16 + lane] = -1;
        float* x = row < NROWL ? outp + (size_t)row * DM : ctxres + (size_t)(row - NROWL) * DM;
        const int mrow = row < NROWL ? (row >> 12) : 16;
        const float* gt = MODc + (size_t)mrow * 6144 + 5120;
        float ss = 0.f;
#pragma unroll
        for (int i = 0; i < 4; ++i) { const int k = 256 * i + 4 * lane;
            float4 xv = xc4[i]; const float4 g = *(const float4*)(gt + k);
            xv.x += g.x * acc[4 * i + 0]; xv.y += g.y * acc[4 * i + 1]; xv.z += g.z * acc[4 * i + 2]; xv.w += g.w * acc[4 * i + 3];
            *(float4*)(x + k) = xv;
            acc[4 * i + 0] = xv.x; acc[4 * i + 1] = xv.y; acc[4 * i + 2] = xv.z; acc[4 * i + 3] = xv.w;
            ss += xv.x * xv.x + xv.y * xv.y + xv.z * xv.z + xv.w * xv.w; }
        myinv = ninv;
#pragma unroll
        for (int i = 0; i < 4; ++i) xc4[i] = xn4[i];
        if (NEXT) {
            ss = wave_sum(ss);
            const float inv = rsqrtf(ss * (1.0f / 1024.0f) + EPSF);
            const float* mod = MODn + (size_t)mrow * 6144;
            float part[16];
#pragma unroll
            for (int j = 0; j < 16; ++j) part[j] = 0.f;
#pragma unroll
            for (int i = 0; i < 4; ++i) { const int k = 256 * i + 4 * lane;
                const float4 g = *(const float4*)(gain + k), sh = *(const float4*)(mod + k), sc = *(const float4*)(mod + 1024 + k);
                float4 h; h.x = acc[4 * i + 0] * inv * g.x * (1.f + sc.x) + sh.x; h.y = acc[4 * i + 1] * inv * g.y * (1.f + sc.y) + sh.y; h.z = acc[4 * i + 2] * inv * g.z * (1.f + sc.z) + sh.z; h.w = acc[4 * i + 3] * inv * g.w * (1.f + sc.w) + sh.w;
                u32x2 w; w.x = pack_bf16(h.x, h.y); w.y = pack_bf16(h.z, h.w);
                *(u32x2*)(U + (size_t)row * DM + k) = w;
#pragma unroll
                for (int j = 0; j < 16; ++j) { const float4 wv = *(const float4*)(Wg + j * 1024 + k); part[j] += h.x * wv.x + h.y * wv.y + h.z * wv.z + h.w * wv.w; }
                asm volatile("" ::: "memory"); }
            float v8[8], v4[4], v2[2], v1;
            { const bool up = (lane & 32) != 0;
#pragma unroll
              for (int j = 0; j < 8; ++j) { const float send = up ? part[j] : part[8 + j], keep = up ? part[8 + j] : part[j]; v8[j] = keep + __shfl_xor(send, 32); } }
            { const bool up = (lane & 16) != 0;
#pragma unroll
              for (int j = 0; j < 4; ++j) { const float send = up ? v8[j] : v8[4 + j], keep = up ? v8[4 + j] : v8[j]; v4[j] = keep + __shfl_xor(send, 16); } }
            { const bool up = (lane & 8) != 0;
#pragma unroll
              for (int j = 0; j < 2; ++j) { const float send = up ? v4[j] : v4[2 + j], keep = up ? v4[2 + j] : v4[j]; v2[j] = keep + __shfl_xor(send, 8); } }
            { const bool up = (lane & 4) != 0; const float send = up ? v2[0] : v2[1], keep = up ? v2[1] : v2[0]; v1 = keep + __shfl_xor(send, 4); }
            v1 += __shfl_xor(v1, 2); v1 += __shfl_xor(v1, 1);
            const int jx = ((lane >> 5) & 1) * 8 + ((lane >> 4) & 1) * 4 + ((lane >> 3) & 1) * 2 + ((lane >> 2) & 1);
            if ((lane & 3) == 0) GT[(size_t)row * 16 + jx] = v1;
        }
    }
    __syncthreads();
}
struct AttnItem { int qrow0, qpos0, qcol, kcol, vcol, ycol; int nt0, krow0, kpos0, masked; int nt1, krow1; float M2, sink2, lam, postscale; const float* subgain; };
#define FA_LD 72

template <int NC>
__device__ __forceinline__ void fattn_item(const bf16_t* __restrict__ P, bf16_t* __restrict__ Y, const AttnItem& it, unsigned char* smem) {
    constexpr int KS = (NC == 2) ? 2 : 4;
    const int tid = my_tid(), lane = tid & 63, w = tid >> 6, h = lane >> 5, lq = lane & 31;
    bf16_t* Kb = (bf16_t*)smem;
    bf16_t* Vb = Kb + 2 * 64 * FA_LD;
    const LAS unsigned char* vlds = (const LAS unsigned char*)(smem) + 2 * 64 * FA_LD * 2;
    bf16x8 qf[NC][KS];
    { const bf16_t* qp = P + (size_t)(it.qrow0 + 32 * w + lq) * PW + it.qcol + 8 * h;
#pragma unroll
      for (int c = 0; c < NC; ++c)
#pragma unroll
          for (int s = 0; s < KS; ++s) qf[c][s] = *(const bf16x8*)(qp + 32 * c + 16 * s); }
    f32x16 O[NC][2]; float lsum[NC];
#pragma unroll
    for (int c = 0; c < NC; ++c) { lsum[c] = 0.f;
#pragma unroll
        for (int dt = 0; dt < 2; ++dt)
#pragma unroll
            for (int r = 0; r < 16; ++r) O[c][dt][r] = 0.f; }
    const int ntot = it.nt0 + it.nt1;
    const int ldkey = tid >> 3, ldch = tid & 7;
    const int vlane = ((4 * h + ((lane & 15) >> 2)) * FA_LD + 16 * ((lane >> 4) & 1) + 4 * (lane & 3)) * 2;
    u32x4 kreg, vreg;
    { const int krow = it.nt0 > 0 ? it.krow0 : it.krow1; const bf16_t* kp = P + (size_t)(krow + ldkey) * PW;
      kreg = *(const u32x4*)(kp + it.kcol + ldch * 8); vreg = *(const u32x4*)(kp + it.vcol + ldch * 8); }
    __syncthreads();
    *(u32x4*)(Kb + ldkey * FA_LD + ldch * 8) = kreg; *(u32x4*)(Vb + ldkey * FA_LD + ldch * 8) = vreg;
    __syncthreads();
    const int qpos = it.qpos0 + 32 * w + lq;
    for (int kt = 0; kt < ntot; ++kt) {
        const int buf = kt & 1;
        int kpos = 0; bool msk = false;
        if (kt < it.nt0) { kpos = it.kpos0 + 64 * kt; msk = it.masked != 0; }
        if (kt + 1 < ntot) { const int k2 = kt + 1; const int krow = k2 < it.nt0 ? it.krow0 + 64 * k2 : it.krow1 + 64 * (k2 - it.nt0);
            const bf16_t* kp = P + (size_t)(krow + ldkey) * PW; kreg = *(const u32x4*)(kp + it.kcol + ldch * 8); vreg = *(const u32x4*)(kp + it.vcol + ldch * 8); }
        bool skip = false;
        if (msk) { const int q0 = it.qpos0 + 32 * w; skip = (kpos > q0 + 31 + 128) || (kpos + 63 < q0 - 128); }
        if (!skip) {
            const bf16_t* kb = Kb + buf * 64 * FA_LD; const LAS unsigned char* vb = vlds + buf * 64 * FA_LD * 2 + vlane;
#pragma unroll
            for (int sub = 0; sub < 2; ++sub) {
                unsigned pk[NC][2][4];
#pragma unroll
                for (int c = 0; c < NC; ++c) {
                    f32x16 S;
#pragma unroll
                    for (int r = 0; r < 16; ++r) S[r] = -it.M2;
#pragma unroll
                    for (int s = 0; s < KS; ++s) { const bf16x8 a = *(const bf16x8*)(kb + (32 * sub + lq) * FA_LD + 32 * c + 16 * s + 8 * h);
                        S = __builtin_amdgcn_mfma_f32_32x32x16_bf16(a, qf[c][s], S, 0, 0, 0); }
                    float pv[16];
#pragma unroll
                    for (int r = 0; r < 16; ++r) { pv[r] = fast_exp2(S[r]);
                        if (NC == 1) { if (msk) { const int d = qpos - (kpos + 32 * sub + CROW(r, lane)); if (d > 128 || d < -128) pv[r] = 0.f; } } }
#pragma unroll
                    for (int r = 0; r < 16; ++r) lsum[c] += pv[r];
#pragma unroll
                    for (int s = 0; s < 2; ++s)
#pragma unroll
                        for (int jj = 0; jj < 4; ++jj) pk[c][s][jj] = pg8::cvt_pk_bf16(pv[8 * s + 2 * jj], pv[8 * s + 2 * jj + 1]);
                }
#pragma unroll
                for (int s = 0; s < 2; ++s)
#pragma unroll
                    for (int dt = 0; dt < 2; ++dt) {
                        const s16x4 lo = tr_read(vb + (32 * sub + 16 * s) * FA_LD * 2 + 64 * dt), hi = tr_read(vb + (32 * sub + 16 * s + 8) * FA_LD * 2 + 64 * dt);
                        const bf16x8 a = __builtin_shufflevector(lo, hi, 0, 1, 2, 3, 4, 5, 6, 7);
#pragma unroll
                        for (int c = 0; c < NC; ++c) { u32x4 bw; bw.x = pk[c][s][0]; bw.y = pk[c][s][1]; bw.z = pk[c][s][2]; bw.w = pk[c][s][3];
                            O[c][dt] = __builtin_amdgcn_mfma_f32_32x32x16_bf16(a, __builtin_bit_cast(bf16x8, bw), O[c][dt], 0, 0, 0); }
                    }
            }
        }
        if (kt + 1 < ntot) { bf16_t* kd = Kb + (buf ^ 1) * 64 * FA_LD; bf16_t* vd = Vb + (buf ^ 1) * 64 * FA_LD;
            *(u32x4*)(kd + ldkey * FA_LD + ldch * 8) = kreg; *(u32x4*)(vd + ldkey * FA_LD + ldch * 8) = vreg; }
        __syncthreads();
    }
    float linv[NC];
#pragma unroll
    for (int c = 0; c < NC; ++c) { const float l = lsum[c] + __shfl_xor(lsum[c], 32); linv[c] = (NC == 1) ? 1.0f / (l + fast_exp2(it.sink2 - it.M2)) : 1.0f / l; }
    bf16_t* yp = Y + (size_t)(it.qrow0 + 32 * w + lq) * DM + it.ycol + 4 * h;
    if (NC == 1) {
#pragma unroll
        for (int dt = 0; dt < 2; ++dt)
#pragma unroll
            for (int g = 0; g < 4; ++g) { u32x2 wv; wv.x = pg8::cvt_pk_bf16(O[0][dt][4 * g] * linv[0], O[0][dt][4 * g + 1] * linv[0]); wv.y = pg8::cvt_pk_bf16(O[0][dt][4 * g + 2] * linv[0], O[0][dt][4 * g + 3] * linv[0]);
                *(u32x2*)(yp + 32 * dt + 8 * g) = wv; }
    } else {
        const float a1 = it.lam * linv[NC - 1];
        float ss = 0.f;
#pragma unroll
        for (int dt = 0; dt < 2; ++dt)
#pragma unroll
            for (int r = 0; r < 16; ++r) { const float v = O[0][dt][r] * linv[0] - a1 * O[NC - 1][dt][r]; O[0][dt][r] = v; ss += v * v; }
        ss += __shfl_xor(ss, 32);
        const float rinv = rsqrtf(ss * (1.0f / 64.0f) + EPSF) * it.postscale;
        const float* sg = it.subgain + 4 * h;
#pragma unroll
        for (int dt = 0; dt < 2; ++dt)
#pragma unroll
            for (int g = 0; g < 4; ++g) { const float4 gg = *(const float4*)(sg + 32 * dt + 8 * g);
                u32x2 wv; wv.x = pg8::cvt_pk_bf16(O[0][dt][4 * g] * rinv * gg.x, O[0][dt][4 * g + 1] * rinv * gg.y); wv.y = pg8::cvt_pk_bf16(O[0][dt][4 * g + 2] * rinv * gg.z, O[0][dt][4 * g + 3] * rinv * gg.w);
                *(u32x2*)(yp + 32 * dt + 8 * g) = wv; }
    }
}


#define FD_RING 4
__device__ __forceinline__ void fattn_d_item(const bf16_t* __restrict__ P, bf16_t* __restrict__ Y, const AttnItem& it, unsigned char* smem) {
    const int tid = my_tid(), lane = tid & 63, w = tid >> 6, h = lane >> 5, lq = lane & 31;
    bf16_t* ring = (bf16_t*)smem;
    const LAS unsigned char* rlds = (const LAS unsigned char*)smem;
    constexpr int TB = 64 * FA_LD * 2;
    bf16x8 qf[2][2];
    { const bf16_t* qp = P + (size_t)(it.qrow0 + 32 * w + lq) * PW + it.qcol + 8 * h;
#pragma unroll
      for (int c = 0; c < 2; ++c)
#pragma unroll
          for (int s = 0; s < 2; ++s) qf[c][s] = *(const bf16x8*)(qp + 32 * c + 16 * s); }
    f32x16 O[2][2]; float lsum[2] = {0.f, 0.f};
#pragma unroll
    for (int c = 0; c < 2; ++c)
#pragma unroll
        for (int dt = 0; dt < 2; ++dt)
#pragma unroll
            for (int r = 0; r < 16; ++r) O[c][dt][r] = 0.f;
    const int ntot = it.nt0 + it.nt1;
    const int ldkey = tid >> 3, ldch = tid & 7;
    const int vlane = ((4 * h + ((lane & 15) >> 2)) * FA_LD + 16 * ((lane >> 4) & 1) + 4 * (lane & 3)) * 2;
    const int klane = (lq * FA_LD + 8 * h) * 2;
#define FD_TROW(k) ((k) < it.nt0 ? it.krow0 + 64 * (k) : it.krow1 + 64 * ((k) - it.nt0))
#define FD_GLOAD(k) do { const bf16_t* kp_ = P + (size_t)(FD_TROW(k) + ldkey) * PW; kreg = *(const u32x4*)(kp_ + it.kcol + ldch * 8); vreg = *(const u32x4*)(kp_ + it.vcol + ldch * 8); } while (0)
#define FD_LSTORE(k) do { bf16_t* d_ = ring + (size_t)((k) & (FD_RING - 1)) * 2 * 64 * FA_LD + ldkey * FA_LD + ldch * 8; *(u32x4*)d_ = kreg; *(u32x4*)(d_ + 64 * FA_LD) = vreg; } while (0)
    u32x4 kreg, vreg;
    __syncthreads();
    FD_GLOAD(0); FD_LSTORE(0);
    if (ntot > 1) { FD_GLOAD(1); FD_LSTORE(1); }
    __syncthreads();
    f32x16 zero16;
#pragma unroll
    for (int r = 0; r < 16; ++r) zero16[r] = 0.f;
    f32x16 S;
    { const LAS unsigned char* kb = rlds + klane;
      S = __builtin_amdgcn_mfma_f32_32x32x16_bf16(*(const LAS bf16x8*)(kb), qf[0][0], zero16, 0, 0, 0);
      S = __builtin_amdgcn_mfma_f32_32x32x16_bf16(*(const LAS bf16x8*)(kb + 32), qf[0][1], S, 0, 0, 0); }
    unsigned pkp[2][4];
#pragma unroll
    for (int s = 0; s < 2; ++s)
#pragma unroll
        for (int j = 0; j < 4; ++j) pkp[s][j] = 0u;
    for (int kt = 0; kt < ntot; ++kt) {
        if (kt + 2 < ntot) FD_GLOAD(kt + 2);
        const LAS unsigned char* cb = rlds + (size_t)(kt & (FD_RING - 1)) * 2 * TB;
        const LAS unsigned char* nb = rlds + (size_t)((kt + 1) & (FD_RING - 1)) * 2 * TB;
        const LAS unsigned char* pb = rlds + (size_t)((kt + FD_RING - 1) & (FD_RING - 1)) * 2 * TB;
#pragma unroll
        for (int u = 0; u < 4; ++u) {
            const int c = u & 1;
            const int nsub = ((u + 1) & 3) >> 1, nc = (u + 1) & 1;
            const int psub = ((u + 3) & 3) >> 1, pc = (u + 3) & 1;
            const LAS unsigned char* ka = ((u < 3) ? cb : nb) + klane + (32 * nsub) * FA_LD * 2 + 64 * nc;
            const LAS unsigned char* va = ((u > 0) ? cb : pb) + TB + vlane + (32 * psub) * FA_LD * 2;
            const bf16x8 kf0 = *(const LAS bf16x8*)(ka), kf1 = *(const LAS bf16x8*)(ka + 32);
            bf16x8 vf[2][2];
#pragma unroll
            for (int s = 0; s < 2; ++s)
#pragma unroll
                for (int dt = 0; dt < 2; ++dt) { const s16x4 lo = tr_read(va + (16 * s) * FA_LD * 2 + 64 * dt), hi = tr_read(va + (16 * s + 8) * FA_LD * 2 + 64 * dt);
                    vf[s][dt] = __builtin_shufflevector(lo, hi, 0, 1, 2, 3, 4, 5, 6, 7); }
            __builtin_amdgcn_sched_barrier(0);
            unsigned pkc[2][4];
#pragma unroll
            for (int s = 0; s < 2; ++s) {
                float pv[8];
#pragma unroll
                for (int j = 0; j < 8; ++j) { pv[j] = fast_exp2(S[8 * s + j]); lsum[c] += pv[j]; }
#pragma unroll
                for (int jj = 0; jj < 4; ++jj) pkc[s][jj] = pg8::cvt_pk_bf16(pv[2 * jj], pv[2 * jj + 1]);
            }
            __builtin_amdgcn_sched_barrier(0);
            if ((u < 3) || (kt + 1 < ntot)) {
                S = __builtin_amdgcn_mfma_f32_32x32x16_bf16(kf0, qf[nc][0], zero16, 0, 0, 0);
                S = __builtin_amdgcn_mfma_f32_32x32x16_bf16(kf1, qf[nc][1], S, 0, 0, 0); }
            if ((u > 0) || (kt > 0)) {
#pragma unroll
                for (int s = 0; s < 2; ++s) { u32x4 bw; bw.x = pkp[s][0]; bw.y = pkp[s][1]; bw.z = pkp[s][2]; bw.w = pkp[s][3];
#pragma unroll
                    for (int dt = 0; dt < 2; ++dt) O[pc][dt] = __builtin_amdgcn_mfma_f32_32x32x16_bf16(vf[s][dt], __builtin_bit_cast(bf16x8, bw), O[pc][dt], 0, 0, 0); } }
            __builtin_amdgcn_sched_barrier(0);
#pragma unroll
            for (int s = 0; s < 2; ++s)
#pragma unroll
                for (int j = 0; j < 4; ++j) pkp[s][j] = pkc[s][j];
        }
        if (kt + 2 < ntot) FD_LSTORE(kt + 2);
        __syncthreads();
    }
    { const LAS unsigned char* va = rlds + (size_t)((ntot - 1) & (FD_RING - 1)) * 2 * TB + TB + vlane + 32 * FA_LD * 2;
#pragma unroll
      for (int s = 0; s < 2; ++s) { u32x4 bw; bw.x = pkp[s][0]; bw.y = pkp[s][1]; bw.z = pkp[s][2]; bw.w = pkp[s][3];
#pragma unroll
          for (int dt = 0; dt < 2; ++dt) {
              const s16x4 lo = tr_read(va + (16 * s) * FA_LD * 2 + 64 * dt), hi = tr_read(va + (16 * s + 8) * FA_LD * 2 + 64 * dt);
              const bf16x8 a = __builtin_shufflevector(lo, hi, 0, 1, 2, 3, 4, 5, 6, 7);
              O[1][dt] = __builtin_amdgcn_mfma_f32_32x32x16_bf16(a, __builtin_bit_cast(bf16x8, bw), O[1][dt], 0, 0, 0); } } }
#undef FD_TROW
#undef FD_GLOAD
#undef FD_LSTORE
    float linv[2];
#pragma unroll
    for (int c = 0; c < 2; ++c) { const float l = lsum[c] + __shfl_xor(lsum[c], 32); linv[c] = 1.0f / l; }
    bf16_t* yp = Y + (size_t)(it.qrow0 + 32 * w + lq) * DM + it.ycol + 4 * h;
    const float a1 = it.lam * linv[1];
    float ss = 0.f;
#pragma unroll
    for (int dt = 0; dt < 2; ++dt)
#pragma unroll
        for (int r = 0; r < 16; ++r) { const float v = O[0][dt][r] * linv[0] - a1 * O[1][dt][r]; O[0][dt][r] = v; ss += v * v; }
    ss += __shfl_xor(ss, 32);
    const float rinv = rsqrtf(ss * (1.0f / 64.0f) + EPSF) * it.postscale;
    const float* sg = it.subgain + 4 * h;
#pragma unroll
    for (int dt = 0; dt < 2; ++dt)
#pragma unroll
        for (int g = 0; g < 4; ++g) { const float4 gg = *(const float4*)(sg + 32 * dt + 8 * g);
            u32x2 wv; wv.x = pg8::cvt_pk_bf16(O[0][dt][4 * g] * rinv * gg.x, O[0][dt][4 * g + 1] * rinv * gg.y); wv.y = pg8::cvt_pk_bf16(O[0][dt][4 * g + 2] * rinv * gg.z, O[0][dt][4 * g + 3] * rinv * gg.w);
            *(u32x2*)(yp + 32 * dt + 8 * g) = wv; }
}

__device__ __forceinline__ float max_abs_vec(const float* g, int n) { float m = 0.f; for (int i = 0; i < n; ++i) m = fmaxf(m, fabsf(g[i])); return m; }

__device__ __forceinline__ void phase_attnA(const Params& p, int l, unsigned char* smem) {
    unsigned char* ws = launder_ws(p.ws);
    const bf16_t* P = (const bf16_t*)(ws + WS_P); bf16_t* Y = (bf16_t*)(ws + WS_U);
    const float bound = 8.0f * LOG2E * 1.02f * max_abs_vec(PIN(I_AQN) + l * 64, 64) * max_abs_vec(PIN(I_AKN) + l * 64, 64);
    for (int x = blockIdx.x; x < 1088; x += gridDim.x) {
        AttnItem it; it.subgain = nullptr; it.lam = 0.f; it.postscale = 1.f;
        int b, h, n;
        if (x < 1024) { b = x >> 6; h = (x >> 4) & 3; n = x & 15;
            const int lo = max(0, 256 * n - 128), hi = min(TL, 256 * n + 384);
            it.qrow0 = b * TL + 256 * n; it.qpos0 = 256 * n; it.nt0 = (hi - lo) >> 6; it.krow0 = b * TL + lo; it.kpos0 = lo; it.masked = 1; }
        else { const int y = x - 1024; b = y >> 2; h = y & 3;
            it.qrow0 = NROWL + b * TCX; it.qpos0 = 0; it.nt0 = 0; it.krow0 = 0; it.kpos0 = 0; it.masked = 0; }
        it.nt1 = 4; it.krow1 = NROWL + b * TCX;
        it.qcol = h * 64; it.kcol = 256 + (h >> 1) * 64; it.vcol = 384 + (h >> 1) * 64; it.ycol = h * 64;
        it.sink2 = PIN(I_ASINK)[l * 4 + h] * LOG2E; it.M2 = fmaxf(bound, it.sink2);
        fattn_item<1>(P, Y, it, smem);
    }
}
__device__ __forceinline__ void phase_attnD(const Params& p, int l, unsigned char* smem) {
    unsigned char* ws = launder_ws(p.ws);
    const bf16_t* P = (const bf16_t*)(ws + WS_P); bf16_t* Y = (bf16_t*)(ws + WS_U);
    const float bound = 5.656854249f * LOG2E * 1.02f * max_abs_vec(PIN(I_DQN) + l * 32, 32) * max_abs_vec(PIN(I_DKN) + l * 32, 32);
    float d1 = 0.f, d2 = 0.f;
    for (int i = 0; i < 32; ++i) { d1 += PIN(I_LQ1)[l * 32 + i] * PIN(I_LK1)[l * 32 + i]; d2 += PIN(I_LQ2)[l * 32 + i] * PIN(I_LK2)[l * 32 + i]; }
    const float lam_init = 0.8f - 0.6f * expf(-0.3f * (float)l);
    const float lam = expf(d1) - expf(d2) + lam_init;
    for (int x = blockIdx.x; x < 1088; x += gridDim.x) {
        AttnItem it; it.subgain = PIN(I_DSUB) + l * 64; it.lam = lam; it.postscale = 1.0f - lam_init; it.sink2 = 0.f; it.M2 = bound;
        int b, h, n;
        if (x < 1024) { b = x >> 6; h = (x >> 4) & 3; n = x & 15;
            it.qrow0 = b * TL + 256 * n; it.qpos0 = 0; it.nt0 = 64; it.krow0 = b * TL; it.kpos0 = 0; it.masked = 0; }
        else { const int y = x - 1024; b = y >> 2; h = y & 3;
            it.qrow0 = NROWL + b * TCX; it.qpos0 = 0; it.nt0 = 0; it.krow0 = 0; it.kpos0 = 0; it.masked = 0; }
        it.nt1 = 4; it.krow1 = NROWL + b * TCX;
        it.qcol = 1536 + h * 64; it.kcol = 1792 + h * 64; it.vcol = 2048 + h * 64; it.ycol = 768 + h * 64;
        if (bound < 100.0f) fattn_d_item(P, Y, it, smem); else fattn_item<2>(P, Y, it, smem);
    }
}

#define HY_ZROWS 4160
#define HY_FLEN 8256
#define HY_OFF_F (HY_ZROWS * 32)
#define HY_OFF_MISC (HY_OFF_F + HY_FLEN * 2)

__device__ __forceinline__ void hy_kloop(const LAS unsigned char* zs, const LAS bf16_t* fs, int w, int lane, f32x4 (&acc)[4][8]) {
    const int i = lane & 15, q = lane >> 4, qq = (lane & 15) >> 2, pp = lane & 3;
    const LAS bf16_t* ap = fs + (4096 - 512 * w + 8 * q - 8 * i);
    const LAS unsigned char* bp = zs + (8 * q + qq) * 32 + pp * 8;
    for (int ks = 0; ks < 129; ++ks) {
        bf16x8 a[4];
#pragma unroll
        for (int m = 0; m < 4; ++m) a[m] = *(const LAS bf16x8*)(ap + 32 * ks - 128 * m);
#pragma unroll
        for (int r = 0; r < 8; ++r) {
            const s16x4 lo = tr_read(bp + (32 * ks + r) * 32), hi = tr_read(bp + (32 * ks + r) * 32 + 128);
            const bf16x8 b = __builtin_shufflevector(lo, hi, 0, 1, 2, 3, 4, 5, 6, 7);
#pragma unroll
            for (int m = 0; m < 4; ++m) acc[m][r] = __builtin_amdgcn_mfma_f32_16x16x32_bf16(a[m], b, acc[m][r], 0, 0, 0);
        }
    }
}
__device__ __forceinline__ float hy_sconv(const bf16_t* u, int t, int T, float c0, float c1, float c2) {
    const int tm = t > 0 ? t - 1 : 0, tp = t < T - 1 ? t + 1 : T - 1;
    const float um = bf2f(u[tm]), u0 = bf2f(u[t]), up = bf2f(u[tp]);
    return (t > 0 ? c0 : 0.f) * um + c1 * u0 + (t < T - 1 ? c2 : 0.f) * up;
}
__device__ __forceinline__ void hy_gate8(const bf16_t* ub  , int t0, float c0, float c1, float c2, float (&g)[8]) {
    const u32x4 raw = *(const u32x4*)ub; const float hl = bf2f(ub[-1]), hr = bf2f(ub[8]);
    float x[10];
    x[0] = t0 > 0 ? hl : 0.f; x[9] = t0 + 8 < 4096 ? hr : 0.f;
    x[1] = bflo(raw.x); x[2] = bfhi(raw.x); x[3] = bflo(raw.y); x[4] = bfhi(raw.y); x[5] = bflo(raw.z); x[6] = bfhi(raw.z); x[7] = bflo(raw.w); x[8] = bfhi(raw.w);
#pragma unroll
    for (int e = 0; e < 8; ++e) g[e] = c0 * x[e] + c1 * x[e + 1] + c2 * x[e + 2];
}
__device__ __forceinline__ float block_sum(float v, float* red  ) {
    v = wave_sum(v);
    __syncthreads();
    if ((my_tid() & 63) == 0) red[my_tid() >> 6] = v;
    __syncthreads();
    float s = 0.f;
#pragma unroll
    for (int w = 0; w < 8; ++w) s += red[w];
    return s;
}

__device__ __forceinline__ void phase_hyena(const Params& p, int l, unsigned char* smem) {
    unsigned char* ws = launder_ws(p.ws);
    LAS unsigned char* lds = (LAS unsigned char*)smem;
    bf16_t* Zs = (bf16_t*)smem; bf16_t* Fs = (bf16_t*)(smem + HY_OFF_F);
    float* fw3c = (float*)(smem + HY_OFF_MISC);
    float* red = fw3c + 256;
    float* HT = (float*)smem;
    const bf16_t* UT = (const bf16_t*)(ws + WS_UT);
    bf16_t* YT = (bf16_t*)(ws + WS_YT);
    const float* H2L = (const float*)(ws + WS_HID2L); const float* H2C = (const float*)(ws + WS_HID2C);
    const float* fw3 = PIN(I_FW3) + (size_t)l * 64 * 1024;
    const float* cw = PIN(I_HYCONV) + (size_t)l * 3 * 768;
    const float da = logf(1e-2f) / 1.5f, db = logf(1e-2f) / 0.3f;
    for (int c = blockIdx.x; c < 256; c += gridDim.x) {
        const int tid = my_tid(), lane = tid & 63, w = tid >> 6;
        bf16_t* FB = (bf16_t*)(ws + WS_FBUF) + (size_t)c * HY_FLEN;
        const float delta = fabsf(da + (float)c * ((db - da) / 255.0f));
        const float bias0 = PIN(I_HYBIAS)[l * 512 + c], bias1 = PIN(I_HYBIAS)[l * 512 + 256 + c];
        __syncthreads();
        if (tid < 256) fw3c[tid] = fw3[(size_t)(tid & 63) * 1024 + (tid >> 6) * 256 + c];
        __syncthreads();
        float ss0 = 0.f, ss1 = 0.f;
#pragma unroll 1
        for (int lag = tid; lag < 4096; lag += NTHR) {
            const float4* hr = (const float4*)(H2L + (size_t)lag * 64);
            float a0 = 0.f, a1 = 0.f, a2 = 0.f, a3 = 0.f;
#pragma unroll
            for (int k4 = 0; k4 < 16; ++k4) { const float4 h = hr[k4];
                a0 += h.x * fw3c[4 * k4] + h.y * fw3c[4 * k4 + 1] + h.z * fw3c[4 * k4 + 2] + h.w * fw3c[4 * k4 + 3];
                a1 += h.x * fw3c[64 + 4 * k4] + h.y * fw3c[64 + 4 * k4 + 1] + h.z * fw3c[64 + 4 * k4 + 2] + h.w * fw3c[64 + 4 * k4 + 3];
                a2 += h.x * fw3c[128 + 4 * k4] + h.y * fw3c[128 + 4 * k4 + 1] + h.z * fw3c[128 + 4 * k4 + 2] + h.w * fw3c[128 + 4 * k4 + 3];
                a3 += h.x * fw3c[192 + 4 * k4] + h.y * fw3c[192 + 4 * k4 + 1] + h.z * fw3c[192 + 4 * k4 + 2] + h.w * fw3c[192 + 4 * k4 + 3]; }
            const float dec = expf(-((float)lag / 4095.0f) * delta);
            a0 *= dec; a1 *= dec; a2 *= dec; a3 *= dec;
            HT[lag] = a0; HT[4096 + lag] = a1; HT[8192 + lag] = a2; HT[12288 + lag] = a3;
            ss0 += a0 * a0 + (lag >= 1 ? a2 * a2 : 0.f); ss1 += a1 * a1 + (lag >= 1 ? a3 * a3 : 0.f);
        }
        ss0 = block_sum(ss0, red); ss1 = block_sum(ss1, red);
        const float n0 = rsqrtf(ss0 + EPSF), n1 = rsqrtf(ss1 + EPSF);
#pragma unroll 1
        for (int x = tid; x < HY_FLEN; x += NTHR) { const int d = 4128 - x; float f0 = 0.f, f1 = 0.f;
            if (d >= 0 && d <= 4095) { f0 = HT[d] * n0; f1 = HT[4096 + d] * n1; } else if (d < 0 && d >= -4095) { f0 = HT[8192 - d] * n0; f1 = HT[12288 - d] * n1; }
            Fs[x] = f2bf(f0); FB[x] = f2bf(f1); }
        __syncthreads();
        for (int idx = tid; idx < 1024; idx += NTHR) { const int rr = idx >> 4; Zs[(rr < 32 ? rr : 4096 + rr) * 16 + (idx & 15)] = 0; }
        { const bf16_t* u = UT + (size_t)c * NROW; const float v0 = cw[c], v1 = cw[768 + c], v2 = cw[1536 + c];
#pragma unroll 2
          for (int idx = tid; idx < 8192; idx += NTHR) { const int b = idx >> 9, t0 = (idx & 511) * 8;
              float g[8]; hy_gate8(u + b * 4096 + t0, t0, v0, v1, v2, g);
#pragma unroll
              for (int i = 0; i < 8; ++i) Zs[(t0 + i + 32) * 16 + b] = f2bf(g[i]); } }
        __syncthreads();
        f32x4 acc[4][8];
#pragma unroll
        for (int m = 0; m < 4; ++m)
#pragma unroll
            for (int r = 0; r < 8; ++r) acc[m][r] = (f32x4){0.f, 0.f, 0.f, 0.f};
        hy_kloop(lds, (const LAS bf16_t*)(lds + HY_OFF_F), w, lane, acc);
        { int lo = lane, wo = w; asm volatile("" : "+v"(lo), "+v"(wo));
          const float g0 = cw[256 + c], g1 = cw[768 + 256 + c], g2 = cw[1536 + 256 + c];
          const int tb0 = 512 * wo + 32 * (lo >> 4);
          const bf16_t* u1 = UT + (size_t)(256 + c) * NROW + (lo & 15) * 4096 + tb0;
          const bf16_t* zp = Zs + (tb0 + 32) * 16 + (lo & 15);
#pragma unroll
          for (int m = 0; m < 4; ++m)
#pragma unroll
              for (int j = 0; j < 4; ++j) { float g[8]; hy_gate8(u1 + 128 * m + 8 * j, tb0 + 128 * m + 8 * j, g0, g1, g2, g);
#pragma unroll
                  for (int r = 0; r < 8; ++r) { const float z = bf2f(zp[(128 * m + r + 8 * j) * 16]); acc[m][r][j] = g[r] * (acc[m][r][j] + bias0 * z); }
                  asm volatile("" ::: "memory"); } }
        __syncthreads();
        { int lo = lane, wo = w; asm volatile("" : "+v"(lo), "+v"(wo));
          bf16_t* zp = Zs + (512 * wo + 32 * (lo >> 4) + 32) * 16 + (lo & 15);
#pragma unroll
          for (int m = 0; m < 4; ++m)
#pragma unroll
              for (int r = 0; r < 8; ++r) {
#pragma unroll
                  for (int j = 0; j < 4; ++j) zp[(128 * m + r + 8 * j) * 16] = f2bf(acc[m][r][j]);
                  asm volatile("" ::: "memory"); } }
        for (int x = tid; x < HY_FLEN / 8; x += NTHR) ((u32x4*)Fs)[x] = ((const u32x4*)FB)[x];
        __syncthreads();
#pragma unroll
        for (int m = 0; m < 4; ++m)
#pragma unroll
            for (int r = 0; r < 8; ++r) acc[m][r] = (f32x4){0.f, 0.f, 0.f, 0.f};
        hy_kloop(lds, (const LAS bf16_t*)(lds + HY_OFF_F), w, lane, acc);
        { int lo = lane, wo = w; asm volatile("" : "+v"(lo), "+v"(wo));
          const float e0 = cw[512 + c], e1 = cw[768 + 512 + c], e2 = cw[1536 + 512 + c];
          const int tb0 = 512 * wo + 32 * (lo >> 4);
          const bf16_t* u2 = UT + (size_t)(512 + c) * NROW + (lo & 15) * 4096 + tb0;
          bf16_t* yo = YT + (size_t)c * NROW + (lo & 15) * 4096 + tb0;
          const bf16_t* zp = Zs + (tb0 + 32) * 16 + (lo & 15);
#pragma unroll
          for (int m = 0; m < 4; ++m)
#pragma unroll
              for (int j = 0; j < 4; ++j) { float g[8]; hy_gate8(u2 + 128 * m + 8 * j, tb0 + 128 * m + 8 * j, e0, e1, e2, g);
#pragma unroll
                  for (int r = 0; r < 8; ++r) { const float z1 = bf2f(zp[(128 * m + r + 8 * j) * 16]); g[r] = g[r] * (acc[m][r][j] + bias1 * z1); }
                  u32x4 o; o.x = pack_bf16(g[0], g[1]); o.y = pack_bf16(g[2], g[3]); o.z = pack_bf16(g[4], g[5]); o.w = pack_bf16(g[6], g[7]);
                  *(u32x4*)(yo + 128 * m + 8 * j) = o;
                  asm volatile("" ::: "memory"); } }
        __syncthreads();
        {   float* HTc = (float*)smem;
            const float v0 = cw[c], v1 = cw[768 + c], v2 = cw[1536 + c], g0 = cw[256 + c], g1 = cw[768 + 256 + c], g2 = cw[1536 + 256 + c], e0 = cw[512 + c], e1 = cw[768 + 512 + c], e2 = cw[1536 + 512 + c];
            float* Zc = HTc + 1024;
            float* Z1c = Zc + 4096;
            float t0 = 0.f, t1 = 0.f;
            if (tid < 256) { const int lag = tid; const float* hr = H2C + (size_t)lag * 64; float a0 = 0.f, a1 = 0.f, a2 = 0.f, a3 = 0.f;
                for (int k = 0; k < 64; ++k) { const float h = hr[k]; a0 += h * fw3c[k]; a1 += h * fw3c[64 + k]; a2 += h * fw3c[128 + k]; a3 += h * fw3c[192 + k]; }
                const float dec = expf(-((float)lag / 255.0f) * delta);
                a0 *= dec; a1 *= dec; a2 *= dec; a3 *= dec;
                HTc[lag] = a0; HTc[256 + lag] = a1; HTc[512 + lag] = a2; HTc[768 + lag] = a3;
                t0 = a0 * a0 + (lag >= 1 ? a2 * a2 : 0.f); t1 = a1 * a1 + (lag >= 1 ? a3 * a3 : 0.f); }
            t0 = block_sum(t0, red); t1 = block_sum(t1, red);
            const float m0 = rsqrtf(t0 + EPSF), m1 = rsqrtf(t1 + EPSF);
            const bf16_t* uc = UT + (size_t)c * NROW + NROWL;
#pragma unroll 1
            for (int idx = tid; idx < 4096; idx += NTHR) { const int b = idx >> 8, t = idx & 255; Zc[t * 16 + b] = hy_sconv(uc + b * 256, t, 256, v0, v1, v2); }
            __syncthreads();
            const bf16_t* u1c = UT + (size_t)(256 + c) * NROW + NROWL; const bf16_t* u2c = UT + (size_t)(512 + c) * NROW + NROWL;
            const int tq = tid & 255, bh = tid >> 8;
            float y[8];
#pragma unroll
            for (int i = 0; i < 8; ++i) y[i] = 0.f;
#pragma unroll 2
            for (int s2 = 0; s2 < 256; ++s2) { const int d = tq - s2; const float h = d >= 0 ? HTc[d] : HTc[512 - d];
                const float4 za = *(const float4*)(Zc + s2 * 16 + 8 * bh), zb = *(const float4*)(Zc + s2 * 16 + 8 * bh + 4);
                y[0] += h * za.x; y[1] += h * za.y; y[2] += h * za.z; y[3] += h * za.w; y[4] += h * zb.x; y[5] += h * zb.y; y[6] += h * zb.z; y[7] += h * zb.w; }
#pragma unroll
            for (int i = 0; i < 8; ++i) { const int b = 8 * bh + i; const float yy = y[i] * m0 + bias0 * Zc[tq * 16 + b];
                Z1c[tq * 16 + b] = hy_sconv(u1c + b * 256, tq, 256, g0, g1, g2) * yy; y[i] = 0.f; }
            __syncthreads();
#pragma unroll 2
            for (int s2 = 0; s2 < 256; ++s2) { const int d = tq - s2; const float h = d >= 0 ? HTc[256 + d] : HTc[768 - d];
                const float4 za = *(const float4*)(Z1c + s2 * 16 + 8 * bh), zb = *(const float4*)(Z1c + s2 * 16 + 8 * bh + 4);
                y[0] += h * za.x; y[1] += h * za.y; y[2] += h * za.z; y[3] += h * za.w; y[4] += h * zb.x; y[5] += h * zb.y; y[6] += h * zb.z; y[7] += h * zb.w; }
#pragma unroll
            for (int i = 0; i < 8; ++i) { const int b = 8 * bh + i; const float yy = y[i] * m1 + bias1 * Z1c[tq * 16 + b];
                YT[(size_t)c * NROW + NROWL + b * 256 + tq] = f2bf(hy_sconv(u2c + b * 256, tq, 256, e0, e1, e2) * yy); }
            __syncthreads();
        }
    }
}

__device__ __forceinline__ void phase_hy_transpose(const Params& p, unsigned char* smem) {
    unsigned char* ws = launder_ws(p.ws);
    const bf16_t* YT = (const bf16_t*)(ws + WS_YT); bf16_t* Y = (bf16_t*)(ws + WS_U);
    bf16_t* tile = (bf16_t*)smem;
    const int tid = my_tid();
    const int ntile = 4 * (NROW / 64);
    for (int it = blockIdx.x; it < ntile; it += gridDim.x) {
        const int ct = it & 3, rt = it >> 2;
        __syncthreads();
        { const int ch = tid >> 3, seg = tid & 7;
          const u32x4 v = *(const u32x4*)(YT + (size_t)(ct * 64 + ch) * NROW + rt * 64 + seg * 8);
          unsigned* d = (unsigned*)(tile + ch * 66 + seg * 8); d[0] = v.x; d[1] = v.y; d[2] = v.z; d[3] = v.w; }
        __syncthreads();
        { const int r = tid >> 3, seg = tid & 7;
          unsigned wv[4];
#pragma unroll
          for (int k = 0; k < 4; ++k) wv[k] = (unsigned)tile[(seg * 8 + 2 * k) * 66 + r] | ((unsigned)tile[(seg * 8 + 2 * k + 1) * 66 + r] << 16);
          u32x4 o; o.x = wv[0]; o.y = wv[1]; o.z = wv[2]; o.w = wv[3];
          *(u32x4*)(Y + (size_t)(rt * 64 + r) * DM + 256 + ct * 64 + seg * 8) = o; }
    }
    __syncthreads();
}
#define ML_ITEMS 4352
__device__ __forceinline__ void ml_decode(int it, int& b, int& head, int& tc, int& tok0, int& jf, int& jb) {
    b = it / 272; const int r = it - b * 272; head = r / 68; tc = r - head * 68;
    tok0 = tc < 4 ? NROWL + b * TCX + 64 * tc : b * TL + 64 * (tc - 4);
    jf = tc; jb = tc < 4 ? 3 - tc : 71 - tc;
}

__device__ __forceinline__ void phase_ml_local(const Params& p, int l, unsigned char* smem) {
    unsigned char* ws = launder_ws(p.ws);
    const int tid = my_tid(), lane = tid & 63, w = tid >> 6;
    bf16_t* Kt = (bf16_t*)smem;
    bf16_t* VwF = Kt + 64 * 72;
    bf16_t* VwB = VwF + 64 * 72;
    float* Vs = (float*)(VwB + 64 * 72);
    float* vec = Vs + 64 * 65;
    float* igf = vec, *igb = vec + 64, *lff = vec + 128, *lfb = vec + 192, *wf = vec + 256, *wb = vec + 320, *scal = vec + 384;
    const bf16_t* P = (const bf16_t*)(ws + WS_P);
    const float* GT = (const float*)(ws + WS_GATES);
    bf16_t* MLA = (bf16_t*)(ws + WS_MLA); float* MLN = (float*)(ws + WS_MLN); float* MLS = (float*)(ws + WS_MLS);
    const float* bg = PIN(I_BGATE) + l * 16;
    for (int it = blockIdx.x; it < ML_ITEMS; it += gridDim.x) {
        int b, head, tc, tok0, jf, jb; ml_decode(it, b, head, tc, tok0, jf, jb);
        __syncthreads();
        { const int s = tid >> 3, ch = tid & 7;
          const bf16_t* pr = P + (size_t)(tok0 + s) * PW + head * 64 + ch * 8;
          const u32x4 kv = *(const u32x4*)(pr + 768), vv = *(const u32x4*)(pr + 1024);
          const unsigned kw[4] = {kv.x, kv.y, kv.z, kv.w}, vw[4] = {vv.x, vv.y, vv.z, vv.w};
#pragma unroll
          for (int i = 0; i < 4; ++i) { Kt[(ch * 8 + 2 * i) * 72 + s] = f2bf(bflo(kw[i]) * 0.125f); Kt[(ch * 8 + 2 * i + 1) * 72 + s] = f2bf(bfhi(kw[i]) * 0.125f);
              Vs[s * 65 + ch * 8 + 2 * i] = bflo(vw[i]); Vs[s * 65 + ch * 8 + 2 * i + 1] = bfhi(vw[i]); } }
        if (tid < 64) { const float* g = GT + (size_t)(tok0 + tid) * 16;
            igf[tid] = g[head] + bg[head]; igb[tid] = g[4 + head] + bg[4 + head]; lff[tid] = log_sigmoid(g[8 + head] + bg[8 + head]); lfb[tid] = log_sigmoid(g[12 + head] + bg[12 + head]); }
        __syncthreads();
        if (tid < 128) {
            const int dirw = tid >> 6, tau = tid & 63, s = dirw ? 63 - tau : tau;
            const float lf = dirw ? lfb[s] : lff[s], ig = dirw ? igb[s] : igf[s];
            float cum = lf;
#pragma unroll
            for (int o = 1; o < 64; o <<= 1) { const float n = __shfl_up(cum, o); if (tau >= o) cum += n; }
            const float B = __shfl(cum, 63);
            const float ge = B - cum + ig;
            const float ml = wave_max(ge);
            (dirw ? wb : wf)[s] = expf(ge - ml);
            if (tau == 0) { scal[2 * dirw] = B; scal[2 * dirw + 1] = ml; } }
        __syncthreads();
        { const int e = tid >> 3, sc = (tid & 7) * 8; u32x4 a, c2; float x[8], y[8];
#pragma unroll
          for (int i = 0; i < 8; ++i) { const float v = Vs[(sc + i) * 65 + e]; x[i] = v * wf[sc + i]; y[i] = v * wb[sc + i]; }
          a.x = pack_bf16(x[0], x[1]); a.y = pack_bf16(x[2], x[3]); a.z = pack_bf16(x[4], x[5]); a.w = pack_bf16(x[6], x[7]);
          c2.x = pack_bf16(y[0], y[1]); c2.y = pack_bf16(y[2], y[3]); c2.z = pack_bf16(y[4], y[5]); c2.w = pack_bf16(y[6], y[7]);
          *(u32x4*)(VwF + e * 72 + sc) = a; *(u32x4*)(VwB + e * 72 + sc) = c2; }
        __syncthreads();
        const int dir = w >> 2, wl = w & 3, te = wl >> 1, tk = wl & 1;
        const int seq = (b * 4 + head) * 2 + dir, j = dir ? jb : jf;
        bf16_t* dst = MLA + ((size_t)seq * 68 + j) * 4096;
        { f32x16 C;
#pragma unroll
          for (int r = 0; r < 16; ++r) C[r] = 0.f;
          C = mma32((dir ? VwB : VwF) + 32 * te * 72, 72, Kt + 32 * tk * 72, 72, 64, C, lane);
#pragma unroll
          for (int r = 0; r < 16; ++r) dst[(32 * te + CROW(r, lane)) * 64 + 32 * tk + (lane & 31)] = f2bf(C[r]); }
        if (wl == 0) {
            const float* wv = dir ? wb : wf; float s = 0.f;
            for (int t = 0; t < 64; ++t) s += wv[t] * bf2f(Kt[lane * 72 + t]);
            MLN[((size_t)seq * 68 + j) * 64 + lane] = s;
            if (lane == 0) { MLS[((size_t)seq * 68 + j) * 4 + 0] = scal[2 * dir]; MLS[((size_t)seq * 68 + j) * 4 + 1] = scal[2 * dir + 1]; }
        }
    }
    __syncthreads();
}

__device__ __forceinline__ void phase_ml_scan(const Params& p) {
    unsigned char* ws = launder_ws(p.ws);
    const int tid = my_tid();
    unsigned* MLA = (unsigned*)(ws + WS_MLA); float* MLN = (float*)(ws + WS_MLN); float* MLS = (float*)(ws + WS_MLS);
    for (int it = blockIdx.x; it < 512; it += gridDim.x) {
        const int seq = it >> 2, part = it & 3;
        unsigned* base = MLA + (size_t)seq * 68 * 2048 + part * 512 + tid;
        float* nb = MLN + (size_t)seq * 68 * 64 + part * 16 + tid;
        float* sc = MLS + (size_t)seq * 68 * 4;
        const bool hasn = tid < 16;
        float m = 0.f, c0 = 0.f, c1 = 0.f, cn = 0.f;
#define ML_SCAN_BATCH(NBATCH, J0) do { unsigned a[NBATCH]; float an[NBATCH], B[NBATCH], ML[NBATCH]; \
            _Pragma("unroll") for (int u = 0; u < NBATCH; ++u) { a[u] = base[(size_t)((J0) + u) * 2048]; an[u] = hasn ? nb[((J0) + u) * 64] : 0.f; B[u] = sc[((J0) + u) * 4]; ML[u] = sc[((J0) + u) * 4 + 1]; } \
            _Pragma("unroll") for (int u = 0; u < NBATCH; ++u) { \
                const float mn = fmaxf(B[u] + m, ML[u]); const float wp = expf(B[u] + m - mn), wa = expf(ML[u] - mn); \
                if (part == 0 && tid == 0) sc[((J0) + u) * 4 + 2] = m; \
                base[(size_t)((J0) + u) * 2048] = pack_bf16(c0, c1); if (hasn) nb[((J0) + u) * 64] = cn; \
                c0 = wp * c0 + wa * bflo(a[u]); c1 = wp * c1 + wa * bfhi(a[u]); cn = wp * cn + wa * an[u]; m = mn; } } while (0)
        for (int j0 = 0; j0 < 64; j0 += 8) ML_SCAN_BATCH(8, j0);
        ML_SCAN_BATCH(4, 64);
#undef ML_SCAN_BATCH
    }
}

__device__ __forceinline__ void phase_ml_out(const Params& p, int l, unsigned char* smem) {
    unsigned char* ws = launder_ws(p.ws);
    const int tid = my_tid(), lane = tid & 63, w = tid >> 6;
    const int DSZ = 71680;
    const bf16_t* P = (const bf16_t*)(ws + WS_P);
    const float* GT = (const float*)(ws + WS_GATES);
    const bf16_t* MLA = (const bf16_t*)(ws + WS_MLA); const float* MLN = (const float*)(ws + WS_MLN); const float* MLS = (const float*)(ws + WS_MLS);
    bf16_t* Y = (bf16_t*)(ws + WS_U);
    const float* bg = PIN(I_BGATE) + l * 16; const float* mln = PIN(I_MLNORM) + l * 64;
    for (int it = blockIdx.x; it < ML_ITEMS; it += gridDim.x) {
        int b, head, tc, tok0, jf, jb; ml_decode(it, b, head, tc, tok0, jf, jb);
        __syncthreads();
        {   const int s = tid >> 3, ch = tid & 7;
            const bf16_t* pr = P + (size_t)(tok0 + s) * PW + head * 64 + ch * 8;
            const u32x4 qv = *(const u32x4*)(pr + 512), kv = *(const u32x4*)(pr + 768), vv = *(const u32x4*)(pr + 1024);
            u32x4 ks; ks.x = pack_bf16(bflo(kv.x) * 0.125f, bfhi(kv.x) * 0.125f); ks.y = pack_bf16(bflo(kv.y) * 0.125f, bfhi(kv.y) * 0.125f);
            ks.z = pack_bf16(bflo(kv.z) * 0.125f, bfhi(kv.z) * 0.125f); ks.w = pack_bf16(bflo(kv.w) * 0.125f, bfhi(kv.w) * 0.125f);
            const unsigned vw[4] = {vv.x, vv.y, vv.z, vv.w};
#pragma unroll
            for (int d = 0; d < 2; ++d) { unsigned char* D = smem + d * DSZ; const int tau = d ? 63 - s : s;
                bf16_t* Qd = (bf16_t*)D; bf16_t* Kd = Qd + 64 * 72; bf16_t* Bd = Kd + 64 * 72 + 64 * 136;
                *(u32x4*)(Qd + tau * 72 + ch * 8) = qv; *(u32x4*)(Kd + tau * 72 + ch * 8) = ks;
#pragma unroll
                for (int i = 0; i < 4; ++i) { Bd[(ch * 8 + 2 * i) * 136 + tau] = (bf16_t)(vw[i] & 0xffff); Bd[(ch * 8 + 2 * i + 1) * 136 + tau] = (bf16_t)(vw[i] >> 16); } }
#pragma unroll
            for (int d = 0; d < 2; ++d) { unsigned char* D = smem + d * DSZ; bf16_t* Bd = (bf16_t*)D + 2 * 64 * 72 + 64 * 136;
                const int seq = (b * 4 + head) * 2 + d, j = d ? jb : jf;
                const bf16_t* st = MLA + ((size_t)seq * 68 + j) * 4096;
                const int e = tid >> 3, k0 = (tid & 7) * 8;
                *(u32x4*)(Bd + e * 136 + 64 + k0) = *(const u32x4*)(st + e * 64 + k0); }
            if (tid < 128) { const int d = tid >> 6, tau = tid & 63, tk = d ? 63 - tau : tau;
                float* vecs = (float*)(smem + d * DSZ + 53248);
                const int seq = (b * 4 + head) * 2 + d, j = d ? jb : jf;
                vecs[3 * 64 + tau] = MLN[((size_t)seq * 68 + j) * 64 + tau];
                const float* g = GT + (size_t)(tok0 + tk) * 16;
                vecs[4 * 64 + tau] = g[4 * d + head] + bg[4 * d + head];
                vecs[5 * 64 + tau] = log_sigmoid(g[8 + 4 * d + head] + bg[8 + 4 * d + head]); }
        }
        __syncthreads();
        if (tid < 128) { const int d = tid >> 6, tau = tid & 63; float* vecs = (float*)(smem + d * DSZ + 53248);
            const int seq = (b * 4 + head) * 2 + d, j = d ? jb : jf;
            const float m = MLS[((size_t)seq * 68 + j) * 4 + 2];
            float cum = vecs[5 * 64 + tau];
#pragma unroll
            for (int o = 1; o < 64; o <<= 1) { const float n = __shfl_up(cum, o); if (tau >= o) cum += n; }
            float mm = vecs[4 * 64 + tau] - cum;
#pragma unroll
            for (int o = 1; o < 64; o <<= 1) { const float n = __shfl_up(mm, o); if (tau >= o) mm = fmaxf(mm, n); }
            const float mt = cum + fmaxf(m, mm);
            vecs[tau] = cum; vecs[64 + tau] = mt; vecs[128 + tau] = expf(cum + m - mt); }
        __syncthreads();
        const int d = w >> 2, wl = w & 3, tt = wl >> 1, tx = wl & 1;
        unsigned char* D = smem + d * DSZ;
        bf16_t* Qd = (bf16_t*)D; bf16_t* Kd = Qd + 64 * 72; bf16_t* Ad = Kd + 64 * 72; bf16_t* Bd = Ad + 64 * 136;
        float* vecs = (float*)(D + 53248); float* Hd = vecs + 7 * 64;
        {   f32x16 S;
#pragma unroll
            for (int r = 0; r < 16; ++r) S[r] = 0.f;
            S = mma32(Qd + 32 * tt * 72, 72, Kd + 32 * tx * 72, 72, 64, S, lane);
            const int s = 32 * tx + (lane & 31); const float bs = vecs[s], igs = vecs[4 * 64 + s];
#pragma unroll
            for (int r = 0; r < 16; ++r) { const int t = 32 * tt + CROW(r, lane);
                const float val = (s <= t) ? S[r] * expf(vecs[t] - bs + igs - vecs[64 + t]) : 0.f;
                Ad[t * 136 + s] = f2bf(val); }
            const int tl = tid & 255, t = tl >> 2, qd = tl & 3; const float wi = vecs[128 + t];
#pragma unroll
            for (int i = 0; i < 16; ++i) Ad[t * 136 + 64 + 16 * qd + i] = f2bf(bf2f(Qd[t * 72 + 16 * qd + i]) * wi);
        }
        __syncthreads();
        {   f32x16 N;
#pragma unroll
            for (int r = 0; r < 16; ++r) N[r] = 0.f;
            N = mma32(Ad + 32 * tt * 136, 136, Bd + 32 * tx * 136, 136, 128, N, lane);
#pragma unroll
            for (int r = 0; r < 16; ++r) Hd[(32 * tt + CROW(r, lane)) * 65 + 32 * tx + (lane & 31)] = N[r];
            const int tl = tid & 255;
            if (tl < 64) { float dn = 0.f; for (int s = 0; s < 64; ++s) dn += bf2f(Ad[tl * 136 + s]) + bf2f(Ad[tl * 136 + 64 + s]) * vecs[3 * 64 + s]; vecs[6 * 64 + tl] = dn; }
        }
        __syncthreads();
        {   const int s = tid >> 3, e0 = (tid & 7) * 8;
            const float* vF = (const float*)(smem + 53248); const float* HF = vF + 7 * 64;
            const float* vB = (const float*)(smem + DSZ + 53248); const float* HB = vB + 7 * 64;
            const int tb = 63 - s;
            const float rf = 1.0f / fmaxf(fabsf(vF[6 * 64 + s]), expf(-vF[64 + s])), rb = 1.0f / fmaxf(fabsf(vB[6 * 64 + tb]), expf(-vB[64 + tb]));
            float y[8], ss = 0.f;
#pragma unroll
            for (int i = 0; i < 8; ++i) { y[i] = HF[s * 65 + e0 + i] * rf + HB[tb * 65 + e0 + i] * rb; ss += y[i] * y[i]; }
            ss += __shfl_xor(ss, 1); ss += __shfl_xor(ss, 2); ss += __shfl_xor(ss, 4);
            const float rinv = rsqrtf(ss * (1.0f / 64.0f) + EPSF);
            const u32x4 ov = *(const u32x4*)(P + (size_t)(tok0 + s) * PW + 1280 + head * 64 + e0);
            const float op[8] = {bflo(ov.x), bfhi(ov.x), bflo(ov.y), bfhi(ov.y), bflo(ov.z), bfhi(ov.z), bflo(ov.w), bfhi(ov.w)};
            float o[8];
#pragma unroll
            for (int i = 0; i < 8; ++i) o[i] = y[i] * rinv * mln[e0 + i] / (1.0f + expf(-op[i]));
            u32x4 wv; wv.x = pack_bf16(o[0], o[1]); wv.y = pack_bf16(o[2], o[3]); wv.z = pack_bf16(o[4], o[5]); wv.w = pack_bf16(o[6], o[7]);
            *(u32x4*)(Y + (size_t)(tok0 + s) * DM + 512 + head * 64 + e0) = wv;
        }
    }
    __syncthreads();
}
#ifndef DUPMASK
#define DUPMASK 0
#endif
#define XBAR() do { XcdBarrier _b; _b.bar = (unsigned*)(launder_ws(p.ws) + WS_BAR); _b.x = xb_xcc_id(); _b.st = xbw; xcd_barrier(_b); if ((DUPMASK >> 13) & 1) xcd_barrier(_b); } while (0)
#define REP(k) for (int _rep = 0; _rep < 1 + ((DUPMASK >> (k)) & 1); ++_rep)
extern __shared__ __attribute__((aligned(16))) unsigned char smem_raw[];

__global__ void __launch_bounds__(NTHR, 2) trunk_fwd(Params p) {
    unsigned char* smem = smem_raw;
    volatile LAS unsigned* xbw = (volatile LAS unsigned*)(smem_raw + LDS_BYTES - 16);
    if (threadIdx.x == 0) { xbw[0] = 0u; xbw[1] = 0u; xbw[2] = 0u; xbw[3] = 0u; }
    __syncthreads();
    (void)xcd_barrier_post((unsigned*)(p.ws + WS_BAR), xbw);
    unsigned char* ws = p.ws;
    LAS unsigned char* lds = (LAS unsigned char*)smem_raw;
    const int G = gridDim.x, c = blockIdx.x;
    phase_W<0>(p, 0, smem);
    XBAR();
    phase_norm<1>(p, 0, smem);
    XBAR();
    for (int l = 0; l < DEPTH; ++l) {
        REP(10) {   pg8::Gemm g; g.A = (const bf16_t*)(ws + WS_U); g.Bt = (const bf16_t*)(ws + WS_U); g.M = 0; g.N = 0; g.K = DM;
            InProjOrder S{G, c}; EpiInProj E{(bf16_t*)(ws + WS_P), (bf16_t*)(ws + WS_UT)};
            pg8::gemm_phase(lds, g, S, E); }
        XBAR();
        phase_prep(p, l, smem);
        XBAR();
        REP(0) phase_hyena(p, l, smem);
        REP(1) phase_attnD(p, l, smem);
        REP(2) phase_attnA(p, l, smem);
        REP(3) phase_ml_local(p, l, smem);
        XBAR();
        phase_ml_scan(p);
        REP(9) phase_hy_transpose(p, smem);
        XBAR();
        REP(4) phase_ml_out(p, l, smem);
        XBAR();
        {   pg8::Gemm g; g.A = (const bf16_t*)(ws + WS_U); g.Bt = (const bf16_t*)(ws + WS_WOUT); g.M = 0; g.N = 0; g.K = DM;
            OutProjOrder S{G, c};
            EpiOut E{l == 0 ? p.in[I_X] : p.out, l == 0 ? p.in[I_CTX] : (const float*)(ws + WS_CTX), p.out, (float*)(ws + WS_CTX), (const float*)(ws + WS_MOD + (size_t)(l & 1) * MOD_BYTES)};
            pg8::gemm_phase(lds, g, S, E); }
        XBAR();
        REP(6) phase_norm<2>(p, l, smem);
        XBAR();
        REP(7) phase_topk(p, smem);
        XBAR();
        REP(11) {   pg8::Gemm g; g.A = (const bf16_t*)(ws + WS_U); g.Bt = (const bf16_t*)(ws + WS_WGU); g.M = 0; g.N = 0; g.K = DM;
            GateUpOrder S{G, c}; EpiGU E{(bf16_t*)(ws + WS_HID)};
            pg8::gemm_phase_gather(lds, g, S, E, (const int*)(ws + WS_SROW)); }
        XBAR();
        REP(12) {   pg8::Gemm g; g.A = (const bf16_t*)(ws + WS_HID); g.Bt = (const bf16_t*)(ws + WS_WD); g.M = 0; g.N = 0; g.K = DM;
            DownOrder S{G, c}; EpiDown E{(bf16_t*)(ws + WS_XE), (const float*)(ws + WS_SGATE)};
            pg8::gemm_phase(lds, g, S, E); }
        REP(5) if (l + 1 < DEPTH) phase_W<2>(p, l + 1, smem);
        XBAR();
        if (l + 1 < DEPTH) { phase_combine<true>(p, l, smem); REP(5) phase_W<1>(p, l + 1, smem); XBAR(); }
        else phase_combine<false>(p, l, smem);
    }
}

extern "C" void kernel_launch(void* const* d_in, const int* in_sizes, int n_in, void* d_out, int out_size, void* d_ws, size_t ws_size, hipStream_t stream) {
    static int grid = 0;
    if (grid == 0) {
        if (n_in != 34 || out_size != NROWL * DM || ws_size < WS_END) { fprintf(stderr, "kernel_launch: unexpected shapes (n_in %d out %d ws %zu need %zu)\n", n_in, out_size, ws_size, (size_t)WS_END); grid = -1; return; }
        int dev = 0, cus = 0;
        if (hipGetDevice(&dev) != hipSuccess || hipDeviceGetAttribute(&cus, hipDeviceAttributeMultiprocessorCount, dev) != hipSuccess) { grid = -1; return; }
        if (hipFuncSetAttribute((const void*)trunk_fwd, hipFuncAttributeMaxDynamicSharedMemorySize, LDS_BYTES) != hipSuccess) { fprintf(stderr, "kernel_launch: hipFuncSetAttribute failed\n"); grid = -1; return; }
        int per_cu = 0;
        if (hipOccupancyMaxActiveBlocksPerMultiprocessor(&per_cu, (const void*)trunk_fwd, NTHR, LDS_BYTES) != hipSuccess || per_cu < 1) { fprintf(stderr, "kernel_launch: occupancy query says %d\n", per_cu); }
        (void)hipGetLastError();
        grid = cus;
        if (grid > 256) grid = 256;
        grid &= ~7;
    }
    if (grid <= 0) return;
    (void)hipMemsetAsync((char*)d_ws + WS_BAR, 0, 16384, stream);
    Params p{};
    for (int i = 0; i < 34; ++i) p.in[i] = (const float*)d_in[i];
    p.out = (float*)d_out; p.ws = (unsigned char*)d_ws;
    hipLaunchKernelGGL(trunk_fwd, dim3(grid), dim3(NTHR), LDS_BYTES, stream, p);
}
```

Baseline: 14.65 ms.

## Skip context work in last layer and fuse diff-attn norm/RoPE into in-proj epilogue

In the final layer, context rows no longer affect the output. The change drops them from the out-projection, norm, top-k, expert GEMMs, attention items, the mLSTM output, the Hyena transpose and the Hyena context-state update. It also moves the differential-attention QK RMSNorm and axial RoPE into the in-projection GEMM epilogue, using a RoPE table precomputed at start, which removes that pass from phase_prep. Smaller edits reorder the softmax row-sum reduction and prefetch the A operand one step ahead in a Hyena loop. These changes rely on correct skip bounds for the last layer and put extra shuffles and table loads into the GEMM epilogue.

```diff
diff --git a/kernel.hip b/kernel.hip
--- a/kernel.hip
+++ b/kernel.hip
@@ -45,7 +45,8 @@
 constexpr size_t WS_INV   = al256(WS_SGATE + (size_t)NSLOT * 4);
 constexpr size_t WS_MLS   = al256(WS_INV + (size_t)NROW * 16 * 4);
 constexpr size_t WS_FBUF  = al256(WS_MLS + (size_t)128 * 68 * 4 * 4);
-constexpr size_t WS_CTX   = al256(WS_FBUF + (size_t)256 * 8256 * 2);
+constexpr size_t WS_ROPE  = al256(WS_FBUF + (size_t)256 * 8256 * 2);
+constexpr size_t WS_CTX   = al256(WS_ROPE + (size_t)64 * 24 * 8);
 constexpr size_t WS_U     = al256(WS_CTX + (size_t)NROWC * DM * 4);
 constexpr size_t WS_WOUT  = al256(WS_U + (size_t)(NROW + 3072) * DM * 2);
 constexpr size_t WS_WGU   = al256(WS_WOUT + (size_t)DM * DM * 2);
@@ -383,24 +384,55 @@
         if (L < 2448) { pg8::static_unit(L, 272, 9, pm, pn); u.pm = pm; u.pn = 272 + pn; }
         else { pg8::static_unit(L - 2448, 3, 272, pm, pn); u.pm = 281 + pm; u.pn = pn; }
         return true; } };
-struct OutProjOrder { int G, c;
+struct OutProjOrder { int G, c, nM;
     __device__ __forceinline__ bool next(int i, Unit& u) const {
-        const int L = i * G + c; if (L >= 1088) return false;
-        pg8::static_unit(L, 272, 4, u.pm, u.pn); return true; } };
-struct GateUpOrder { int G, c;
+        const int L = i * G + c; if (L >= nM * 4) return false;
+        pg8::static_unit(L, nM, 4, u.pm, u.pn); return true; } };
+struct GateUpOrder { int G, c, nM;
     __device__ __forceinline__ bool next(int i, Unit& u) const {
-        const int L = i * G + c; if (L >= 4352) return false;
-        const int e = L / 272; int pm, pn; pg8::static_unit(L - e * 272, 34, 8, pm, pn); u.pm = e * 34 + pm; u.pn = e * 8 + pn; return true; } };
-struct DownOrder { int G, c;
+        const int per = nM * 8; const int L = i * G + c; if (L >= 16 * per) return false;
+        const int e = L / per; int pm, pn; pg8::static_unit(L - e * per, nM, 8, pm, pn); u.pm = e * 34 + pm; u.pn = e * 8 + pn; return true; } };
+struct DownOrder { int G, c, nM;
     __device__ __forceinline__ bool next(int i, Unit& u) const {
-        const int L = i * G + c; if (L >= 2176) return false;
-        const int e = L / 136; int pm, pn; pg8::static_unit(L - e * 136, 34, 4, pm, pn); u.pm = e * 34 + pm; u.pn = e * 4 + pn; return true; } };
-
-struct EpiInProj { static constexpr bool PERM = true; bf16_t* P; bf16_t* UT;
+        const int per = nM * 4; const int L = i * G + c; if (L >= 16 * per) return false;
+        const int e = L / per; int pm, pn; pg8::static_unit(L - e * per, nM, 4, pm, pn); u.pm = e * 34 + pm; u.pn = e * 4 + pn; return true; } };
+
+struct EpiInProj { static constexpr bool PERM = true; bf16_t* P; bf16_t* UT; const float* dqn; const float* dkn; const float2* ropeD;
     __device__ __forceinline__ void operator()(const f32x4 (&acc)[2][2][4][2], const Unit& u, int wr, int wc, int fr, int fq) const {
         bf16_t* base; int ldc, rt, ct;
         if (u.pn >= 272) { base = P; ldc = PW; rt = u.pm; ct = u.pn - 272; } else { base = UT; ldc = NROW; rt = u.pm - 281; ct = u.pn; }
         const int row0 = rt * 256 + wr * 64 + fr, col0 = ct * 256 + wc * 32 + 8 * fq;
+        if (u.pn >= 272 && (ct == 6 || ct == 7)) {
+            const float* gnp = (ct == 6 ? dqn : dkn) + 8 * fq;
+            const float4 ga = *(const float4*)gnp, gb = *(const float4*)(gnp + 4);
+            const float gn[8] = {ga.x, ga.y, ga.z, ga.w, gb.x, gb.y, gb.z, gb.w};
+            const float qs = ct == 6 ? 0.17677669529663687f * LOG2E : 1.0f;
+            const bool hi = (fq & 1) != 0;
+#pragma unroll
+            for (int ai = 0; ai < 2; ++ai)
+#pragma unroll
+                for (int m = 0; m < 4; ++m) { const int row = row0 + ai * 128 + m * 16; const bool lat = row < NROWL; const int t = row & 4095;
+                    const int pos = (fq >> 1) == 0 ? (t >> 6) : (t & 63);
+                    const float4* rp = (const float4*)(ropeD + pos * 8);
+                    const float4 r0 = rp[0], r1 = rp[1], r2 = rp[2], r3 = rp[3];
+                    const float cs[8] = {r0.x, r0.z, r1.x, r1.z, r2.x, r2.z, r3.x, r3.z}, sn[8] = {r0.y, r0.w, r1.y, r1.w, r2.y, r2.w, r3.y, r3.w};
+                    bf16_t* rowp = base + (size_t)row * ldc + col0;
+#pragma unroll
+                    for (int bj = 0; bj < 2; ++bj) { const f32x4 v0 = acc[ai][bj][m][0], v1 = acc[ai][bj][m][1];
+                        float x[8] = {v0[0], v0[1], v0[2], v0[3], v1[0], v1[1], v1[2], v1[3]};
+                        float ss = 0.f;
+#pragma unroll
+                        for (int i = 0; i < 8; ++i) ss += x[i] * x[i];
+                        ss += __shfl_xor(ss, 16); ss += __shfl_xor(ss, 32);
+                        const float inv = rsqrtf(ss * (1.0f / 32.0f) + EPSF);
+                        float o[8];
+#pragma unroll
+                        for (int i = 0; i < 8; ++i) { const float y = x[i] * inv * gn[i]; const float pr = __shfl_xor(y, 16);
+                            o[i] = (lat ? (hi ? y * cs[i] + pr * sn[i] : y * cs[i] - pr * sn[i]) : y) * qs; }
+                        u32x4 w; w.x = pg8::cvt_pk_bf16(o[0], o[1]); w.y = pg8::cvt_pk_bf16(o[2], o[3]); w.z = pg8::cvt_pk_bf16(o[4], o[5]); w.w = pg8::cvt_pk_bf16(o[6], o[7]);
+                        *(u32x4*)(rowp + bj * 128) = w; } }
+            return;
+        }
 #pragma unroll
         for (int ai = 0; ai < 2; ++ai)
 #pragma unroll
@@ -491,6 +523,11 @@
 __device__ __forceinline__ void phase_W(const Params& p, int l, unsigned char* smem) {
     unsigned char* ws = launder_ws(p.ws);
     const int tid = my_tid(), G = gridDim.x, bid = blockIdx.x;
+    if (PART == 0 && bid == 0) {
+        float2* rA = (float2*)(ws + WS_ROPE); float2* rD = rA + 64 * 16;
+        for (int idx = tid; idx < 64 * 16; idx += NTHR) { const int pos = idx >> 4, f = idx & 15; const float inv = powf(10000.0f, -(float)f / 16.0f); float sn, cs; sincosf((float)pos * inv, &sn, &cs); rA[idx] = make_float2(cs, sn); }
+        for (int idx = tid; idx < 64 * 8; idx += NTHR) { const int pos = idx >> 3, f = idx & 7; const float inv = powf(10000.0f, -(float)f / 8.0f); float sn, cs; sincosf((float)pos * inv, &sn, &cs); rD[idx] = make_float2(cs, sn); }
+    }
     if (PART == 0) { int4* inv4 = (int4*)(ws + WS_INV); const int n4 = NROW * 16 / 4;
       for (int i = bid * NTHR + tid; i < n4; i += G * NTHR) inv4[i] = make_int4(-1, -1, -1, -1); }
     const float* w_in = PIN(I_WIN) + (size_t)l * DM * INW;
@@ -596,9 +633,10 @@
     { const int row = blockIdx.x * 8 + wave; const float* src = row < NROWL ? xl + (size_t)row * DM : xc + (size_t)(row - NROWL) * DM;
 #pragma unroll
       for (int i = 0; i < 4; ++i) cur[i] = *(const float4*)(src + 256 * i + 4 * lane); }
-    for (int row = blockIdx.x * 8 + wave; row < NROW; row += rstride) {
+    const int nrows = (WHICH == 2 && l == DEPTH - 1) ? NROWL : NROW;
+    for (int row = blockIdx.x * 8 + wave; row < nrows; row += rstride) {
         float4 nxt[4];
-        { const int r2 = row + rstride < NROW ? row + rstride : row; const float* s2 = r2 < NROWL ? xl + (size_t)r2 * DM : xc + (size_t)(r2 - NROWL) * DM;
+        { const int r2 = row + rstride < nrows ? row + rstride : row; const float* s2 = r2 < NROWL ? xl + (size_t)r2 * DM : xc + (size_t)(r2 - NROWL) * DM;
 #pragma unroll
           for (int i = 0; i < 4; ++i) nxt[i] = *(const float4*)(s2 + 256 * i + 4 * lane); }
         const float* mod = MOD + (size_t)(row < NROWL ? (row >> 12) : 16) * 6144 + (WHICH == 1 ? 0 : 3072);
@@ -654,14 +692,14 @@
     const float* aqn = PIN(I_AQN) + l * 64; const float* akn = PIN(I_AKN) + l * 64;
     const float* dqn = PIN(I_DQN) + l * 32; const float* dkn = PIN(I_DKN) + l * 32;
     const int rstride = gridDim.x * 8;
-    const int vecA = min(lane >> 3, 5), chA = lane & 7, vecD = lane >> 2, chD = lane & 3;
-    u32x4 rawA, rawD;
-    { const int row = blockIdx.x * 8 + wave; const bf16_t* pr = P + (size_t)row * PW; rawA = *(const u32x4*)(pr + vecA * 64 + chA * 8); rawD = *(const u32x4*)(pr + 1536 + vecD * 32 + chD * 8); }
+    const int vecA = min(lane >> 3, 5), chA = lane & 7;
+    u32x4 rawA;
+    { const int row = blockIdx.x * 8 + wave; const bf16_t* pr = P + (size_t)row * PW; rawA = *(const u32x4*)(pr + vecA * 64 + chA * 8); }
     for (int row = blockIdx.x * 8 + wave; row < NROW; row += rstride) {
         const bool lat = row < NROWL; const int t = row & 4095; const int prow = t >> 6, pcol = t & 63;
         bf16_t* pr = P + (size_t)row * PW;
-        u32x4 nxtA, nxtD;
-        { const int r2 = row + rstride < NROW ? row + rstride : row; const bf16_t* p2 = P + (size_t)r2 * PW; nxtA = *(const u32x4*)(p2 + vecA * 64 + chA * 8); nxtD = *(const u32x4*)(p2 + 1536 + vecD * 32 + chD * 8); }
+        u32x4 nxtA;
+        { const int r2 = row + rstride < NROW ? row + rstride : row; const bf16_t* p2 = P + (size_t)r2 * PW; nxtA = *(const u32x4*)(p2 + vecA * 64 + chA * 8); }
         {
             const int vec = vecA, ch = chA; const bool act = lane < 48;
             bf16_t* ptr = pr + vec * 64 + ch * 8;
@@ -681,26 +719,7 @@
                 if (lat) { const float2 cs = ropeA[pos * 16 + 8 * (ch & 1) + i]; o[i] = (half == 0 ? y * cs.x - pr2 * cs.y : y * cs.x + pr2 * cs.y) * qs; } else o[i] = y * qs; }
             if (act) { u32x4 w; w.x = pack_bf16(o[0], o[1]); w.y = pack_bf16(o[2], o[3]); w.z = pack_bf16(o[4], o[5]); w.w = pack_bf16(o[6], o[7]); *(u32x4*)ptr = w; }
         }
-        {
-            const int vec = vecD, ch = chD;
-            bf16_t* ptr = pr + 1536 + vec * 32 + ch * 8;
-            const u32x4 raw = rawD;
-            float x[8]; x[0] = bflo(raw.x); x[1] = bfhi(raw.x); x[2] = bflo(raw.y); x[3] = bfhi(raw.y); x[4] = bflo(raw.z); x[5] = bfhi(raw.z); x[6] = bflo(raw.w); x[7] = bfhi(raw.w);
-            float ss = 0.f;
-#pragma unroll
-            for (int i = 0; i < 8; ++i) ss += x[i] * x[i];
-            ss += __shfl_xor(ss, 1); ss += __shfl_xor(ss, 2);
-            const float inv = rsqrtf(ss * (1.0f / 32.0f) + EPSF);
-            const float* gn = (vec < 8 ? dqn : dkn) + ch * 8;
-            const float qs = vec < 8 ? 0.17677669529663687f * LOG2E : 1.0f;
-            const int axis = ch >> 1, half = ch & 1; const int pos = axis == 0 ? prow : pcol;
-            float o[8];
-#pragma unroll
-            for (int i = 0; i < 8; ++i) { const float y = x[i] * inv * gn[i]; const float pr2 = __shfl_xor(y, 1);
-                if (lat) { const float2 cs = ropeD[pos * 8 + i]; o[i] = (half == 0 ? y * cs.x - pr2 * cs.y : y * cs.x + pr2 * cs.y) * qs; } else o[i] = y * qs; }
-            u32x4 w; w.x = pack_bf16(o[0], o[1]); w.y = pack_bf16(o[2], o[3]); w.z = pack_bf16(o[4], o[5]); w.w = pack_bf16(o[6], o[7]); *(u32x4*)ptr = w;
-        }
-        rawA = nxtA; rawD = nxtD;
+        rawA = nxtA;
     }
     __syncthreads();
 }
@@ -719,7 +738,7 @@
     return pre + inc - v;
 }
 
-__device__ __forceinline__ void phase_topk(const Params& p, unsigned char* smem) {
+__device__ __forceinline__ void phase_topk(const Params& p, int l, unsigned char* smem) {
     unsigned char* ws = launder_ws(p.ws);
     const int tid = my_tid();
     unsigned* keys = (unsigned*)smem;
@@ -728,7 +747,8 @@
     int* ctl = sb + 16;
     const float* AFF = (const float*)(ws + WS_AFF);
     int* SROW = (int*)(ws + WS_SROW); float* SGATE = (float*)(ws + WS_SGATE); int* INV = (int*)(ws + WS_INV);
-    for (int it = blockIdx.x; it < 512; it += gridDim.x) {
+    const int nlists = (l == DEPTH - 1) ? 256 : 512;
+    for (int it = blockIdx.x; it < nlists; it += gridDim.x) {
         const int kind = it >> 8, b = (it >> 4) & 15, e = it & 15;
         const int N = kind ? 256 : 4096, K = kind ? CAPC : CAPL;
         const int rowbase = kind ? NROWL + b * 256 : b * 4096;
@@ -803,9 +823,10 @@
       const float* x = row < NROWL ? outp + (size_t)row * DM : ctxres + (size_t)(row - NROWL) * DM;
 #pragma unroll
       for (int i = 0; i < 4; ++i) xc4[i] = *(const float4*)(x + 256 * i + 4 * lane); }
-    for (int row = blockIdx.x * 8 + wave; row < NROW; row += rstride) {
+    const int nrows = NEXT ? NROW : NROWL;
+    for (int row = blockIdx.x * 8 + wave; row < nrows; row += rstride) {
         int ninv; float4 xn4[4];
-        { const int r2 = row + rstride < NROW ? row + rstride : row; ninv = INV[(size_t)r2 * 16 + (lane & 15)];
+        { const int r2 = row + rstride < nrows ? row + rstride : row; ninv = INV[(size_t)r2 * 16 + (lane & 15)];
           const float* x2 = r2 < NROWL ? outp + (size_t)r2 * DM : ctxres + (size_t)(r2 - NROWL) * DM;
 #pragma unroll
           for (int i = 0; i < 4; ++i) xn4[i] = *(const float4*)(x2 + 256 * i + 4 * lane); }
@@ -1045,7 +1066,8 @@
             for (int s = 0; s < 2; ++s) {
                 float pv[8];
 #pragma unroll
-                for (int j = 0; j < 8; ++j) { pv[j] = fast_exp2(S[8 * s + j]); lsum[c] += pv[j]; }
+                for (int j = 0; j < 8; ++j) pv[j] = fast_exp2(S[8 * s + j]);
+                lsum[c] += ((pv[0] + pv[1]) + (pv[2] + pv[3])) + ((pv[4] + pv[5]) + (pv[6] + pv[7]));
 #pragma unroll
                 for (int jj = 0; jj < 4; ++jj) pkc[s][jj] = pg8::cvt_pk_bf16(pv[2 * jj], pv[2 * jj + 1]);
             }
@@ -1105,7 +1127,8 @@
     unsigned char* ws = launder_ws(p.ws);
     const bf16_t* P = (const bf16_t*)(ws + WS_P); bf16_t* Y = (bf16_t*)(ws + WS_U);
     const float bound = 8.0f * LOG2E * 1.02f * max_abs_vec(PIN(I_AQN) + l * 64, 64) * max_abs_vec(PIN(I_AKN) + l * 64, 64);
-    for (int x = blockIdx.x; x < 1088; x += gridDim.x) {
+    const int nitems = (l == DEPTH - 1) ? 1024 : 1088;
+    for (int x = blockIdx.x; x < nitems; x += gridDim.x) {
         AttnItem it; it.subgain = nullptr; it.lam = 0.f; it.postscale = 1.f;
         int b, h, n;
         if (x < 1024) { b = x >> 6; h = (x >> 4) & 3; n = x & 15;
@@ -1127,7 +1150,8 @@
     for (int i = 0; i < 32; ++i) { d1 += PIN(I_LQ1)[l * 32 + i] * PIN(I_LK1)[l * 32 + i]; d2 += PIN(I_LQ2)[l * 32 + i] * PIN(I_LK2)[l * 32 + i]; }
     const float lam_init = 0.8f - 0.6f * expf(-0.3f * (float)l);
     const float lam = expf(d1) - expf(d2) + lam_init;
-    for (int x = blockIdx.x; x < 1088; x += gridDim.x) {
+    const int nitems = (l == DEPTH - 1) ? 1024 : 1088;
+    for (int x = blockIdx.x; x < nitems; x += gridDim.x) {
         AttnItem it; it.subgain = PIN(I_DSUB) + l * 64; it.lam = lam; it.postscale = 1.0f - lam_init; it.sink2 = 0.f; it.M2 = bound;
         int b, h, n;
         if (x < 1024) { b = x >> 6; h = (x >> 4) & 3; n = x & 15;
@@ -1149,10 +1173,16 @@
     const int i = lane & 15, q = lane >> 4, qq = (lane & 15) >> 2, pp = lane & 3;
     const LAS bf16_t* ap = fs + (4096 - 512 * w + 8 * q - 8 * i);
     const LAS unsigned char* bp = zs + (8 * q + qq) * 32 + pp * 8;
+    bf16x8 an[4];
+#pragma unroll
+    for (int m = 0; m < 4; ++m) an[m] = *(const LAS bf16x8*)(ap - 128 * m);
+#pragma unroll 1
     for (int ks = 0; ks < 129; ++ks) {
         bf16x8 a[4];
 #pragma unroll
-        for (int m = 0; m < 4; ++m) a[m] = *(const LAS bf16x8*)(ap + 32 * ks - 128 * m);
+        for (int m = 0; m < 4; ++m) a[m] = an[m];
+#pragma unroll
+        for (int m = 0; m < 4; ++m) an[m] = *(const LAS bf16x8*)(ap + 32 * (ks + 1) - 128 * m);
 #pragma unroll
         for (int r = 0; r < 8; ++r) {
             const s16x4 lo = tr_read(bp + (32 * ks + r) * 32), hi = tr_read(bp + (32 * ks + r) * 32 + 128);
@@ -1289,7 +1319,7 @@
                   *(u32x4*)(yo + 128 * m + 8 * j) = o;
                   asm volatile("" ::: "memory"); } }
         __syncthreads();
-        {   float* HTc = (float*)smem;
+        if (l < DEPTH - 1) {   float* HTc = (float*)smem;
             const float v0 = cw[c], v1 = cw[768 + c], v2 = cw[1536 + c], g0 = cw[256 + c], g1 = cw[768 + 256 + c], g2 = cw[1536 + 256 + c], e0 = cw[512 + c], e1 = cw[768 + 512 + c], e2 = cw[1536 + 512 + c];
             float* Zc = HTc + 1024;
             float* Z1c = Zc + 4096;
@@ -1331,12 +1361,12 @@
     }
 }
 
-__device__ __forceinline__ void phase_hy_transpose(const Params& p, unsigned char* smem) {
+__device__ __forceinline__ void phase_hy_transpose(const Params& p, int l, unsigned char* smem) {
     unsigned char* ws = launder_ws(p.ws);
     const bf16_t* YT = (const bf16_t*)(ws + WS_YT); bf16_t* Y = (bf16_t*)(ws + WS_U);
     bf16_t* tile = (bf16_t*)smem;
     const int tid = my_tid();
-    const int ntile = 4 * (NROW / 64);
+    const int ntile = 4 * ((l == DEPTH - 1 ? NROWL : NROW) / 64);
     for (int it = blockIdx.x; it < ntile; it += gridDim.x) {
         const int ct = it & 3, rt = it >> 2;
         __syncthreads();
@@ -1459,6 +1489,7 @@
     const float* bg = PIN(I_BGATE) + l * 16; const float* mln = PIN(I_MLNORM) + l * 64;
     for (int it = blockIdx.x; it < ML_ITEMS; it += gridDim.x) {
         int b, head, tc, tok0, jf, jb; ml_decode(it, b, head, tc, tok0, jf, jb);
+        if (l == DEPTH - 1 && tc < 4) continue;
         __syncthreads();
         {   const int s = tid >> 3, ch = tid & 7;
             const bf16_t* pr = P + (size_t)(tok0 + s) * PW + head * 64 + ch * 8;
@@ -1569,8 +1600,9 @@
     phase_norm<1>(p, 0, smem);
     XBAR();
     for (int l = 0; l < DEPTH; ++l) {
+        const bool last = (l == DEPTH - 1);
         REP(10) {   pg8::Gemm g; g.A = (const bf16_t*)(ws + WS_U); g.Bt = (const bf16_t*)(ws + WS_U); g.M = 0; g.N = 0; g.K = DM;
-            InProjOrder S{G, c}; EpiInProj E{(bf16_t*)(ws + WS_P), (bf16_t*)(ws + WS_UT)};
+            InProjOrder S{G, c}; EpiInProj E{(bf16_t*)(ws + WS_P), (bf16_t*)(ws + WS_UT), PIN(I_DQN) + l * 32, PIN(I_DKN) + l * 32, (const float2*)(ws + WS_ROPE) + 64 * 16};
             pg8::gemm_phase(lds, g, S, E); }
         XBAR();
         phase_prep(p, l, smem);
@@ -1581,29 +1613,29 @@
         REP(3) phase_ml_local(p, l, smem);
         XBAR();
         phase_ml_scan(p);
-        REP(9) phase_hy_transpose(p, smem);
+        REP(9) phase_hy_transpose(p, l, smem);
         XBAR();
         REP(4) phase_ml_out(p, l, smem);
         XBAR();
         {   pg8::Gemm g; g.A = (const bf16_t*)(ws + WS_U); g.Bt = (const bf16_t*)(ws + WS_WOUT); g.M = 0; g.N = 0; g.K = DM;
-            OutProjOrder S{G, c};
+            OutProjOrder S{G, c, last ? 256 : 272};
             EpiOut E{l == 0 ? p.in[I_X] : p.out, l == 0 ? p.in[I_CTX] : (const float*)(ws + WS_CTX), p.out, (float*)(ws + WS_CTX), (const float*)(ws + WS_MOD + (size_t)(l & 1) * MOD_BYTES)};
             pg8::gemm_phase(lds, g, S, E); }
         XBAR();
         REP(6) phase_norm<2>(p, l, smem);
         XBAR();
-        REP(7) phase_topk(p, smem);
+        REP(7) phase_topk(p, l, smem);
         XBAR();
         REP(11) {   pg8::Gemm g; g.A = (const bf16_t*)(ws + WS_U); g.Bt = (const bf16_t*)(ws + WS_WGU); g.M = 0; g.N = 0; g.K = DM;
-            GateUpOrder S{G, c}; EpiGU E{(bf16_t*)(ws + WS_HID)};
+            GateUpOrder S{G, c, last ? 32 : 34}; EpiGU E{(bf16_t*)(ws + WS_HID)};
             pg8::gemm_phase_gather(lds, g, S, E, (const int*)(ws + WS_SROW)); }
         XBAR();
         REP(12) {   pg8::Gemm g; g.A = (const bf16_t*)(ws + WS_HID); g.Bt = (const bf16_t*)(ws + WS_WD); g.M = 0; g.N = 0; g.K = DM;
-            DownOrder S{G, c}; EpiDown E{(bf16_t*)(ws + WS_XE), (const float*)(ws + WS_SGATE)};
+            DownOrder S{G, c, last ? 32 : 34}; EpiDown E{(bf16_t*)(ws + WS_XE), (const float*)(ws + WS_SGATE)};
             pg8::gemm_phase(lds, g, S, E); }
         REP(5) if (l + 1 < DEPTH) phase_W<2>(p, l + 1, smem);
         XBAR();
-        if (l + 1 < DEPTH) { phase_combine<true>(p, l, smem); REP(5) phase_W<1>(p, l + 1, smem); XBAR(); }
+        if (l + 1 < DEPTH) { REP(14) phase_combine<true>(p, l, smem); REP(5) phase_W<1>(p, l + 1, smem); XBAR(); }
         else phase_combine<false>(p, l, smem);
     }
 }
```

Result: faster. 14.35 ms (-2.1%).
